# Kernel optimization log

Measured on AMD Instinct MI355X. Metric: run time of the kernel, lower is better.

## Reference

```python
"""Hybrid decoder trunk (YOCO-style dual path): mLSTM self-decoder layers, then MoBA block-sparse cross-decoder layers.

Layers 0..N_A-1: x += mLSTM(RMSNorm(x)); x += ConvFFN(RMSNorm(x)).
After layer N_A-1 (including its ConvFFN), one shared K/V (QK-normed, partial-rotary K, per-block key means)
is computed from the residual stream and reused by every later layer.
Layers N_A..DEPTH-1: x += MoBA(own Q, shared K/V); x += ConvFFN(RMSNorm(x)).
Input x: (BATCH, SEQ, D_MODEL) float32. Output: (BATCH, SEQ, D_MODEL).
"""
import jax, jax.numpy as jnp
from jax import lax

D_MODEL = 1024
BATCH = 1
SEQ = 16384
DEPTH = 4

N_A = DEPTH // 2
N_B = DEPTH - N_A
M_HEADS = 4
M_DQK = 128
M_DV = D_MODEL // M_HEADS
M_CHUNK = 64
M_SPLITS = [M_HEADS * M_DQK, 2 * M_HEADS * M_DQK, 2 * M_HEADS * M_DQK + M_HEADS * M_DV,
            2 * M_HEADS * M_DQK + 2 * M_HEADS * M_DV, 2 * M_HEADS * M_DQK + 2 * M_HEADS * M_DV + M_HEADS]
M_IN = 2 * M_HEADS * M_DQK + 2 * M_HEADS * M_DV + 2 * M_HEADS
A_HEADS = 8
A_DH = D_MODEL // A_HEADS
ROT_DIM = A_DH // 4
ROPE_THETA = 500000.0
MOBA_BLOCK = 256
MOBA_TOPK = 3
Q_BLOCK = 128
D_FF = 2816
CONV_W = 3
EPS = 1e-6


def rmsnorm(x, g):
    xf = x.astype(jnp.float32)
    y = xf * lax.rsqrt(jnp.mean(xf * xf, axis=-1, keepdims=True) + EPS)
    return (y * g.astype(jnp.float32)).astype(x.dtype)


def rope_tables(s_len):
    pos = jnp.arange(s_len, dtype=jnp.float32)
    inv = ROPE_THETA ** (-jnp.arange(0, ROT_DIM, 2, dtype=jnp.float32) / ROT_DIM)
    ang = pos[:, None] * inv[None, :]
    return jnp.cos(ang), jnp.sin(ang)


def apply_partial_rope(t, cos, sin):
    half = ROT_DIM // 2
    t1, t2, rest = t[..., :half], t[..., half:ROT_DIM], t[..., ROT_DIM:]
    c = cos[None, :, None, :].astype(t.dtype)
    s = sin[None, :, None, :].astype(t.dtype)
    return jnp.concatenate([t1 * c - t2 * s, t2 * c + t1 * s, rest], axis=-1)


def mlstm_chunkwise(q, k, v, i_pre, f_pre):
    b_, s_, h_, dk = q.shape
    nc = s_ // M_CHUNK

    def to_chunks(t):
        t = t.astype(jnp.float32).reshape((b_, nc, M_CHUNK, h_) + t.shape[3:])
        return jnp.moveaxis(jnp.moveaxis(t, 1, 0), 3, 2)

    qc, kc, vc = to_chunks(q), to_chunks(k), to_chunks(v)
    ic = to_chunks(i_pre)
    lfc = to_chunks(jax.nn.log_sigmoid(f_pre.astype(jnp.float32)))
    tri = jnp.tril(jnp.ones((M_CHUNK, M_CHUNK), dtype=bool))

    def step(carry, inp):
        c_st, n_st, m_st = carry
        qb, kb, vb, ib, lfb = inp
        bcum = jnp.cumsum(lfb, axis=-1)
        dmat = jnp.where(tri, bcum[..., :, None] - bcum[..., None, :] + ib[..., None, :], -jnp.inf)
        inter = bcum + m_st[..., None]
        m_t = jnp.maximum(inter, jnp.max(dmat, axis=-1))
        w_inter = jnp.exp(inter - m_t)
        s = jnp.einsum('bhtd,bhsd->bhts', qb, kb) * jnp.exp(dmat - m_t[..., None])
        num = w_inter[..., None] * jnp.einsum('bhtd,bhde->bhte', qb, c_st) + jnp.einsum('bhts,bhse->bhte', s, vb)
        den = w_inter * jnp.einsum('bhtd,bhd->bht', qb, n_st) + jnp.sum(s, axis=-1)
        h = num / jnp.maximum(jnp.abs(den), jnp.exp(-m_t))[..., None]
        b_last = bcum[..., -1]
        g = b_last[..., None] - bcum + ib
        m_new = jnp.maximum(b_last + m_st, jnp.max(g, axis=-1))
        decay = jnp.exp(b_last + m_st - m_new)
        wk = jnp.exp(g - m_new[..., None])[..., None] * kb
        c_new = decay[..., None, None] * c_st + jnp.einsum('bhsd,bhse->bhde', wk, vb)
        n_new = decay[..., None] * n_st + jnp.sum(wk, axis=-2)
        return (c_new, n_new, m_new), h

    dv = v.shape[-1]
    init = (jnp.zeros((b_, h_, dk, dv), jnp.float32), jnp.zeros((b_, h_, dk), jnp.float32),
            jnp.zeros((b_, h_), jnp.float32))
    _, hs = lax.scan(step, init, (qc, kc, vc, ic, lfc))
    return jnp.transpose(hs, (1, 0, 3, 2, 4)).reshape(b_, s_, h_, dv)


def mlstm_mixer(x, norm_g, w_in, b_gates, h_norm_g, w_out):
    b_, s_, _ = x.shape
    u = rmsnorm(x, norm_g) @ w_in
    q, k, v, o, gi, gf = jnp.split(u, M_SPLITS, axis=-1)
    q = q.reshape(b_, s_, M_HEADS, M_DQK) * (M_DQK ** -0.5)
    k = k.reshape(b_, s_, M_HEADS, M_DQK)
    v = v.reshape(b_, s_, M_HEADS, M_DV)
    i_pre = gi.astype(jnp.float32) + b_gates[0]
    f_pre = gf.astype(jnp.float32) + b_gates[1]
    h = mlstm_chunkwise(q, k, v, i_pre, f_pre)
    h = rmsnorm(h, h_norm_g.reshape(M_HEADS, M_DV)).reshape(b_, s_, M_HEADS * M_DV)
    h = h * jax.nn.sigmoid(o.astype(jnp.float32))
    return h.astype(x.dtype) @ w_out


def conv_ffn(x, norm_g, w_up, conv_w, conv_b, w_down):
    s_ = x.shape[1]
    u = rmsnorm(x, norm_g) @ w_up
    up = jnp.pad(u, ((0, 0), (CONV_W - 1, 0), (0, 0)))
    c = conv_b + up[:, 0:s_] * conv_w[0]
    for j in range(1, CONV_W):
        c = c + up[:, j:j + s_] * conv_w[j]
    val, gate = jnp.split(c, 2, axis=-1)
    return (jax.nn.silu(gate) * val) @ w_down


def shared_kv(x, norm_g, w_kv, k_norm_g, cos, sin):
    b_, s_, _ = x.shape
    kv = rmsnorm(x, norm_g) @ w_kv
    k, v = jnp.split(kv, 2, axis=-1)
    k = apply_partial_rope(rmsnorm(k.reshape(b_, s_, A_HEADS, A_DH), k_norm_g), cos, sin)
    v = v.reshape(b_, s_, A_HEADS, A_DH)
    nb = -(-s_ // MOBA_BLOCK)
    pad = nb * MOBA_BLOCK - s_
    k = jnp.pad(k, ((0, 0), (0, pad), (0, 0), (0, 0)))
    v = jnp.pad(v, ((0, 0), (0, pad), (0, 0), (0, 0)))
    kb = k.reshape(b_, nb, MOBA_BLOCK, A_HEADS, A_DH).transpose(0, 3, 1, 2, 4)
    vb = v.reshape(b_, nb, MOBA_BLOCK, A_HEADS, A_DH).transpose(0, 3, 1, 2, 4)
    kmean = jnp.mean(kb.astype(jnp.float32), axis=3).astype(kb.dtype)
    return kb, vb, kmean


def moba_mixer(x, norm_g, w_q, q_norm_g, w_o, kb, vb, kmean, cos, sin):
    b_, s_, _ = x.shape
    q = (rmsnorm(x, norm_g) @ w_q).reshape(b_, s_, A_HEADS, A_DH)
    q = apply_partial_rope(rmsnorm(q, q_norm_g), cos, sin) * (A_DH ** -0.5)
    q = q.transpose(0, 2, 1, 3)
    nb = kb.shape[2]
    n_topk = min(MOBA_TOPK, nb)
    bidx = jnp.arange(b_)[:, None, None, None]
    hidx = jnp.arange(A_HEADS)[None, :, None, None]
    n_sel = n_topk * MOBA_BLOCK

    def attend_block(qi):
        start = qi * Q_BLOCK
        cur = start // MOBA_BLOCK
        qb = lax.dynamic_slice_in_dim(q, start, Q_BLOCK, axis=2)
        gate = jnp.einsum('bhqd,bhnd->bhqn', qb, kmean).astype(jnp.float32)
        gate = jnp.where(jnp.arange(nb) < cur, gate, -jnp.inf)
        _, sel = lax.top_k(gate, n_topk)
        sel_valid = jnp.arange(n_topk) < cur
        kg = kb[bidx, hidx, sel]
        vg = vb[bidx, hidx, sel]
        l_sel = jnp.einsum('bhqd,bhqjkd->bhqjk', qb, kg).astype(jnp.float32)
        l_sel = jnp.where(sel_valid[:, None], l_sel, -jnp.inf).reshape(b_, A_HEADS, Q_BLOCK, n_sel)
        ko = lax.dynamic_index_in_dim(kb, cur, axis=2, keepdims=False)
        vo = lax.dynamic_index_in_dim(vb, cur, axis=2, keepdims=False)
        l_own = jnp.einsum('bhqd,bhkd->bhqk', qb, ko).astype(jnp.float32)
        qpos = start + jnp.arange(Q_BLOCK)
        kpos = cur * MOBA_BLOCK + jnp.arange(MOBA_BLOCK)
        l_own = jnp.where(kpos[None, :] <= qpos[:, None], l_own, -jnp.inf)
        p = jax.nn.softmax(jnp.concatenate([l_sel, l_own], axis=-1), axis=-1).astype(vb.dtype)
        p_sel = p[..., :n_sel].reshape(b_, A_HEADS, Q_BLOCK, n_topk, MOBA_BLOCK)
        p_own = p[..., n_sel:]
        return jnp.einsum('bhqjk,bhqjkd->bhqd', p_sel, vg) + jnp.einsum('bhqk,bhkd->bhqd', p_own, vo)

    o = lax.map(attend_block, jnp.arange(s_ // Q_BLOCK))
    o = o.transpose(1, 0, 3, 2, 4).reshape(b_, s_, A_HEADS * A_DH)
    return o @ w_o


def setup_inputs(seed: int = 0) -> dict:
    key = jax.random.key(seed)
    ks = jax.random.split(key, 20)
    f32 = jnp.float32

    def w(k, shape, fan_in, scale=1.0):
        return jax.random.normal(k, shape, f32) * (scale * fan_in ** -0.5)

    def gain(k, shape):
        return 1.0 + 0.05 * jax.random.normal(k, shape, f32)

    res_scale = (2 * DEPTH) ** -0.5
    gate_base = jnp.stack([jnp.zeros((M_HEADS,), f32), jnp.linspace(3.0, 6.0, M_HEADS, dtype=f32)])
    return {
        'x': jax.random.normal(ks[0], (BATCH, SEQ, D_MODEL), f32),
        'a_norm': gain(ks[1], (N_A, D_MODEL)),
        'a_w_in': w(ks[2], (N_A, D_MODEL, M_IN), D_MODEL),
        'a_b_gates': gate_base[None] + 0.1 * jax.random.normal(ks[3], (N_A, 2, M_HEADS), f32),
        'a_h_norm': gain(ks[4], (N_A, M_HEADS * M_DV)),
        'a_w_out': w(ks[5], (N_A, D_MODEL, D_MODEL), D_MODEL, res_scale),
        'kv_norm': gain(ks[6], (D_MODEL,)),
        'w_kv': w(ks[7], (D_MODEL, 2 * D_MODEL), D_MODEL),
        'k_norm': gain(ks[8], (A_DH,)),
        'b_norm': gain(ks[9], (N_B, D_MODEL)),
        'b_w_q': w(ks[10], (N_B, D_MODEL, D_MODEL), D_MODEL),
        'b_q_norm': gain(ks[11], (N_B, A_DH)),
        'b_w_o': w(ks[12], (N_B, D_MODEL, D_MODEL), D_MODEL, res_scale),
        'f_norm': gain(ks[13], (DEPTH, D_MODEL)),
        'f_w_up': w(ks[14], (DEPTH, D_MODEL, 2 * D_FF), D_MODEL),
        'f_conv_w': w(ks[15], (DEPTH, CONV_W, 2 * D_FF), CONV_W),
        'f_conv_b': 0.02 * jax.random.normal(ks[16], (DEPTH, 2 * D_FF), f32),
        'f_w_down': w(ks[17], (DEPTH, D_FF, D_MODEL), D_FF, res_scale),
    }


def reference(x, a_norm, a_w_in, a_b_gates, a_h_norm, a_w_out, kv_norm, w_kv, k_norm,
              b_norm, b_w_q, b_q_norm, b_w_o, f_norm, f_w_up, f_conv_w, f_conv_b, f_w_down):
    cos, sin = rope_tables(x.shape[1])
    h = x
    kb = vb = kmean = None
    for l in range(DEPTH):
        if l < N_A:
            h = h + mlstm_mixer(h, a_norm[l], a_w_in[l], a_b_gates[l], a_h_norm[l], a_w_out[l])
        else:
            j = l - N_A
            h = h + moba_mixer(h, b_norm[j], b_w_q[j], b_q_norm[j], b_w_o[j], kb, vb, kmean, cos, sin)
        h = h + conv_ffn(h, f_norm[l], f_w_up[l], f_conv_w[l], f_conv_b[l], f_w_down[l])
        if l == N_A - 1:
            kb, vb, kmean = shared_kv(h, kv_norm, w_kv, k_norm, cos, sin)
    return h
```

## Files before the change

### kernel.hip

```cpp
#include <hip/hip_runtime.h>
#include <cstdio>
#include <cstdint>

#define MIXERS 2
#define DUP 0
#define REPS(k) ((DUP) == (k) ? 2 : 1)
#ifndef PROBE
#define PROBE 0
#endif

namespace pg8 {
#define PG8_LAS __attribute__((address_space(3)))
typedef unsigned short bf16_t;
typedef short bf16x8 __attribute__((ext_vector_type(8)));
typedef float f32x4 __attribute__((ext_vector_type(4)));
typedef unsigned u32x4 __attribute__((ext_vector_type(4)));
typedef unsigned u32x2 __attribute__((ext_vector_type(2)));
constexpr int BM = 256, BK = 64, HALF = 128, HTB = HALF * BK * 2, STAGE_BYTES = 8 * HTB, NXCD = 8, WGM = 8;

__host__ __device__ __forceinline__ int lds_byte(int r, int c) { const int st = (r >> 4) * 2 + (c >> 5), rr = r & 15, cc = c & 31, ob = rr * 64 + cc * 2; return st * 1024 + (ob ^ (((ob >> 9) & 1) << 5)); }
__host__ __device__ __forceinline__ void stage_rc(int b, int& R, int& C) { const int st = b / 1024, sb = b % 1024, swz = sb ^ (((sb >> 9) & 1) << 5); R = (st >> 1) * 16 + swz / 64; C = (st & 1) * 32 + (swz % 64) / 2; }
__host__ __device__ __forceinline__ int perm32(int rho) { const int n = rho >> 4, i = rho & 15; return 8 * (i >> 2) + 4 * n + (i & 3); }

struct Unit { int pm, pn; };
struct Gemm { const bf16_t* A; const bf16_t* Bt; int M, N, K, a_rows; };

struct StaticOrder {
    int nM, nN, nwg, G, c;
    __host__ __device__ void init(int M, int N, int G_, int c_) { nM = M / BM; nN = N / BM; nwg = nM * nN; G = G_; c = c_; }
    __host__ __device__ bool next(int i, Unit& u) const {
        const long L = (long)i * G + c; if (L >= nwg) return false;
        int wgid = (int)L; { const int q = nwg / NXCD, r = nwg % NXCD, xcd = wgid % NXCD, off = wgid / NXCD; wgid = (xcd < r ? xcd * (q + 1) : r * (q + 1) + (xcd - r) * q) + off; }
        const int nig = WGM * nN, gid = wgid / nig, fm = gid * WGM, gsz = (nM - fm) < WGM ? (nM - fm) : WGM;
        u.pm = fm + ((wgid % nig) % gsz); u.pn = (wgid % nig) / gsz; return true;
    }
    __device__ __forceinline__ void a_ready(const Unit&) const {}
    __device__ __forceinline__ void done(const Unit&) const {}
};

__device__ __forceinline__ float sh_idx(float v, int src) { return __builtin_bit_cast(float, __builtin_amdgcn_ds_bpermute(src << 2, __builtin_bit_cast(int, v))); }
__device__ __forceinline__ float sh_xor(float v, int o, int lane) { return sh_idx(v, lane ^ o); }
template <int CTRL, int ROWMASK = 0xf> __device__ __forceinline__ float dpp_add(float v) { return v + __builtin_bit_cast(float, __builtin_amdgcn_update_dpp(0, __builtin_bit_cast(int, v), CTRL, ROWMASK, 0xf, true)); }
__device__ __forceinline__ float half_sum_hi(float v) { v = dpp_add<0xB1>(v); v = dpp_add<0x4E>(v); v = dpp_add<0x141>(v); v = dpp_add<0x140>(v); return dpp_add<0x142, 0xA>(v); }
__device__ __forceinline__ float oct_sum(float v) { v = dpp_add<0xB1>(v); v = dpp_add<0x4E>(v); return dpp_add<0x141>(v); }
typedef float f32x2n __attribute__((ext_vector_type(2)));
typedef __bf16 bf16x2n __attribute__((ext_vector_type(2)));
__device__ __forceinline__ unsigned cvt_pk_bf16n(float lo, float hi) { unsigned r; asm volatile("s_nop 0\n\tv_cvt_pk_bf16_f32 %0, %1, %2" : "=v"(r) : "v"(lo), "v"(hi)); return r; }
__device__ __forceinline__ unsigned cvt_pk_bf16(float lo, float hi) { unsigned r; asm volatile("v_cvt_pk_bf16_f32 %0, %1, %2" : "=v"(r) : "v"(lo), "v"(hi)); return r; }
__device__ __forceinline__ float rstd4(const float* ss4, int row) { const f32x4 p = *(const f32x4*)(ss4 + (size_t)row * 4); return rsqrtf(((p[0] + p[1]) + (p[2] + p[3])) * (1.0f / 1024.0f) + 1e-6f); }
#define EPI_BAR() do { asm volatile("s_waitcnt lgkmcnt(0)" ::: "memory"); __builtin_amdgcn_s_barrier(); asm volatile("" ::: "memory"); } while (0)

constexpr int TT = 16384, DD = 1024;
constexpr float NEPS = 1e-6f;

struct EpiRes {
    static constexpr bool PERM = true;
    bf16_t* hb; float* ss; float* fout;
    __device__ __forceinline__ void operator()(f32x4 (&acc)[2][2][4][2], const Unit& u, int wr, int wc, int fr_, int fq_, PG8_LAS unsigned char* el, int wid, int lane_) const {
        int ln_ = lane_; asm volatile("" : "+v"(ln_)); const int lane = ln_, fr = ln_ & 15, fq = ln_ >> 4; (void)fr_; (void)fq_;
        u32x4 pre[2][4][2];
#pragma unroll
        for (int ai = 0; ai < 2; ++ai)
#pragma unroll
            for (int m = 0; m < 4; ++m)
#pragma unroll
                for (int bj = 0; bj < 2; ++bj) pre[ai][m][bj] = *(const u32x4*)(hb + (size_t)(u.pm * BM + ai * HALF + wr * 64 + m * 16 + fr) * DD + u.pn * BM + bj * HALF + wc * 32 + 8 * fq);
#pragma unroll
        for (int ai = 0; ai < 2; ++ai)
#pragma unroll
            for (int m = 0; m < 4; ++m) {
                const int row = u.pm * BM + ai * HALF + wr * 64 + m * 16 + fr; float s = 0.f;
#pragma unroll
                for (int bj = 0; bj < 2; ++bj) {
                    const size_t off = (size_t)row * DD + u.pn * BM + bj * HALF + wc * 32 + 8 * fq;
                    const u32x4 p = pre[ai][m][bj];
                    f32x4 v0 = acc[ai][bj][m][0], v1 = acc[ai][bj][m][1];
                    v0[0] += __builtin_bit_cast(float, p[0] << 16); v0[1] += __builtin_bit_cast(float, p[0] & 0xffff0000u); v0[2] += __builtin_bit_cast(float, p[1] << 16); v0[3] += __builtin_bit_cast(float, p[1] & 0xffff0000u);
                    v1[0] += __builtin_bit_cast(float, p[2] << 16); v1[1] += __builtin_bit_cast(float, p[2] & 0xffff0000u); v1[2] += __builtin_bit_cast(float, p[3] << 16); v1[3] += __builtin_bit_cast(float, p[3] & 0xffff0000u);
                    if (fout) { *(f32x4*)(fout + off) = v0; *(f32x4*)(fout + off + 4) = v1; }
                    u32x4 w; w.x = cvt_pk_bf16(v0[0], v0[1]); w.y = cvt_pk_bf16(v0[2], v0[3]); w.z = cvt_pk_bf16(v1[0], v1[1]); w.w = cvt_pk_bf16(v1[2], v1[3]);
                    *(u32x4*)(hb + off) = w;
                    s += (v0[0] * v0[0] + v0[1] * v0[1]) + (v0[2] * v0[2] + v0[3] * v0[3]) + (v1[0] * v1[0] + v1[1] * v1[1]) + (v1[2] * v1[2] + v1[3] * v1[3]);
                }
                s += sh_xor(s, 16, lane); s += sh_xor(s, 32, lane);
                if (fq == 0) ((PG8_LAS float*)el)[(ai * HALF + wr * 64 + m * 16 + fr) * 4 + wc] = s;
            }
        EPI_BAR();
        { const int tid2 = wid * 64 + lane;
          if (ss && tid2 < 256) { const f32x4 p = *(const PG8_LAS f32x4*)((PG8_LAS float*)el + tid2 * 4); ss[(size_t)(u.pm * BM + tid2) * 4 + u.pn] = (p[0] + p[1]) + (p[2] + p[3]); } }
        EPI_BAR();
    }
};

struct EpiConv {
    static constexpr bool PERM = true;
    bf16_t* act; const float* ss; const float* cw; const float* cb;
    static __device__ __forceinline__ float ror1(float v) { return __builtin_bit_cast(float, __builtin_amdgcn_update_dpp(0, __builtin_bit_cast(int, v), 0x121, 0xf, 0xf, false)); }
    static __device__ __forceinline__ float ror2(float v) { return __builtin_bit_cast(float, __builtin_amdgcn_update_dpp(0, __builtin_bit_cast(int, v), 0x122, 0xf, 0xf, false)); }
    __device__ __forceinline__ void operator()(f32x4 (&acc)[2][2][4][2], const Unit& u, int wr, int wc, int fr_, int fq_, PG8_LAS unsigned char* el, int wid, int lane_) const {
        int ln_ = lane_; asm volatile("" : "+v"(ln_)); const int lane = ln_, fr = ln_ & 15, fq = ln_ >> 4; (void)lane; (void)fr_; (void)fq_;
        const int t0 = u.pm * 254 - 2;
        const int cl = wc * 32 + 8 * fq;
        float rs[2][4]; f32x4 cp[2][2][4];
#pragma unroll
        for (int ai = 0; ai < 2; ++ai)
#pragma unroll
            for (int m = 0; m < 4; ++m) { const int t = t0 + ai * HALF + wr * 64 + m * 16 + fr; rs[ai][m] = (t >= 0 && t < TT) ? rstd4(ss, t) : 0.f; }
#pragma unroll
        for (int n = 0; n < 2; ++n)
#pragma unroll
            for (int bj = 0; bj < 2; ++bj) { const int scol = (bj ? 2816 : 0) + u.pn * HALF + cl + 4 * n;
                cp[n][bj][0] = *(const f32x4*)(cw + scol); cp[n][bj][1] = *(const f32x4*)(cw + 5632 + scol); cp[n][bj][2] = *(const f32x4*)(cw + 2 * 5632 + scol); cp[n][bj][3] = *(const f32x4*)(cb + scol); }
#pragma unroll
        for (int ai = 0; ai < 2; ++ai)
#pragma unroll
            for (int m = 0; m < 4; ++m)
#pragma unroll
                for (int bj = 0; bj < 2; ++bj)
#pragma unroll
                    for (int n = 0; n < 2; ++n) acc[ai][bj][m][n] = acc[ai][bj][m][n] * rs[ai][m];
        PG8_LAS float* X = (PG8_LAS float*)el;
#pragma unroll
        for (int ai = 0; ai < 2; ++ai) { const int B = 2 * ai + wr;
            if (B < 3 && fr >= 14) {
#pragma unroll
                for (int bj = 0; bj < 2; ++bj)
#pragma unroll
                    for (int n = 0; n < 2; ++n) *(PG8_LAS f32x4*)(X + (B * 2 + (fr - 14)) * 256 + bj * HALF + cl + 4 * n) = acc[ai][bj][3][n];
            } }
        EPI_BAR();
#pragma unroll
        for (int n = 0; n < 2; ++n) {
#pragma unroll
            for (int bj = 0; bj < 2; ++bj) {
                const f32x4 w0 = cp[n][bj][0], w1 = cp[n][bj][1], w2 = cp[n][bj][2], bb = cp[n][bj][3];
#pragma unroll
                for (int ai = 0; ai < 2; ++ai) {
                    const int B = 2 * ai + wr;
                    f32x4 p1 = (f32x4){0.f, 0.f, 0.f, 0.f}, p2 = p1;
                    if (B > 0) { const f32x4 e0 = *(const PG8_LAS f32x4*)(X + ((B - 1) * 2 + 0) * 256 + bj * HALF + cl + 4 * n), e1 = *(const PG8_LAS f32x4*)(X + ((B - 1) * 2 + 1) * 256 + bj * HALF + cl + 4 * n);
                        p1 = e1; p2 = (fr == 0) ? e0 : e1; }
#pragma unroll
                    for (int m = 0; m < 4; ++m) {
                        f32x4 cur = acc[ai][bj][m][n]; f32x4 s1, s2;
                        asm volatile("" : "+v"(cur));
#pragma unroll
                        for (int i = 0; i < 4; ++i) { s1[i] = ror1(cur[i]); s2[i] = ror2(cur[i]); }
                        const f32x4 q1 = (fr >= 1) ? s1 : p1, q2 = (fr >= 2) ? s2 : p2;
                        f32x4 res = bb + w0 * q2 + w1 * q1 + w2 * cur;
                        asm volatile("" : "+v"(res), "+v"(s1), "+v"(s2));
                        acc[ai][bj][m][n] = res;
                        p1 = s1; p2 = s2;
                    }
                }
            }
        }
#pragma unroll
        for (int ai = 0; ai < 2; ++ai)
#pragma unroll
            for (int m = 0; m < 4; ++m) {
                const int r = ai * HALF + wr * 64 + m * 16 + fr, t = t0 + r;
                u32x4 w; float a[8];
#pragma unroll
                for (int n = 0; n < 2; ++n)
#pragma unroll
                    for (int i = 0; i < 4; ++i) { const float v = acc[ai][0][m][n][i], g = acc[ai][1][m][n][i]; a[4 * n + i] = v * g * __builtin_amdgcn_rcpf(1.0f + __builtin_amdgcn_exp2f(-1.4426950408889634f * g)); }
                w.x = cvt_pk_bf16(a[0], a[1]); w.y = cvt_pk_bf16(a[2], a[3]); w.z = cvt_pk_bf16(a[4], a[5]); w.w = cvt_pk_bf16(a[6], a[7]);
                if (r >= 2 && t < TT) *(u32x4*)(act + (size_t)t * 2816 + u.pn * HALF + cl) = w;
            }
        EPI_BAR();
    }
};


struct EpiIn {
    static constexpr bool PERM = true;
    bf16_t* q; bf16_t* k; bf16_t* og; const float* ss;
    __device__ __forceinline__ void operator()(f32x4 (&acc)[2][2][4][2], const Unit& u, int wr, int wc, int fr_, int fq_, PG8_LAS unsigned char* el, int wid, int lane_) const {
        int ln_ = lane_; asm volatile("" : "+v"(ln_)); const int lane = ln_, fr = ln_ & 15, fq = ln_ >> 4; (void)lane; (void)fr_; (void)fq_;
        bf16_t* dst; int ldc, c0; float sc;
        if (u.pn < 2) { dst = q; ldc = 512; c0 = 256 * u.pn; sc = 0.08838834764831845f; }
        else { dst = og; ldc = 1024; c0 = 256 * (u.pn - 2); sc = 1.f; }
#pragma unroll
        for (int ai = 0; ai < 2; ++ai)
#pragma unroll
            for (int m = 0; m < 4; ++m) {
                const int row = u.pm * BM + ai * HALF + wr * 64 + m * 16 + fr;
                const float rs = rstd4(ss, row) * sc;
#pragma unroll
                for (int bj = 0; bj < 2; ++bj) {
                    const f32x4 v0 = acc[ai][bj][m][0] * rs, v1 = acc[ai][bj][m][1] * rs;
                    u32x4 w; w.x = cvt_pk_bf16(v0[0], v0[1]); w.y = cvt_pk_bf16(v0[2], v0[3]); w.z = cvt_pk_bf16(v1[0], v1[1]); w.w = cvt_pk_bf16(v1[2], v1[3]);
                    *(u32x4*)(dst + (size_t)row * ldc + c0 + bj * HALF + wc * 32 + 8 * fq) = w;
                }
            }
    }
};
struct EpiInT {
    static constexpr bool PERM = true;
    bf16_t* o; const float* ss; int nrows, ch; const float* wgt;
    __device__ __forceinline__ void operator()(f32x4 (&acc)[2][2][4][2], const Unit& u, int wr, int wc, int fr_, int fq_, PG8_LAS unsigned char* el, int wid, int lane_) const {
        int ln_ = lane_; asm volatile("" : "+v"(ln_)); const int lane = ln_, fr = ln_ & 15, fq = ln_ >> 4; (void)lane; (void)fr_; (void)fq_;
#pragma unroll
        for (int bj = 0; bj < 2; ++bj) {
            const int t = u.pn * BM + bj * HALF + wc * 32 + 8 * fq;
            f32x4 r0, r1;
#pragma unroll
            for (int i = 0; i < 4; ++i) { r0[i] = rstd4(ss, t + i); r1[i] = rstd4(ss, t + 4 + i); }
            if (wgt && u.pm >= 2) { const float* wp = wgt + (size_t)(u.pm - 2) * TT + t; r0 = r0 * *(const f32x4*)wp; r1 = r1 * *(const f32x4*)(wp + 4); }
#pragma unroll
            for (int ai = 0; ai < 2; ++ai)
#pragma unroll
                for (int m = 0; m < 4; ++m) {
                    const int row = u.pm * BM + ai * HALF + wr * 64 + m * 16 + fr;
                    const f32x4 v0 = acc[ai][bj][m][0] * r0, v1 = acc[ai][bj][m][1] * r1;
                    u32x4 w; w.x = cvt_pk_bf16(v0[0], v0[1]); w.y = cvt_pk_bf16(v0[2], v0[3]); w.z = cvt_pk_bf16(v1[0], v1[1]); w.w = cvt_pk_bf16(v1[2], v1[3]);
                    if (ch) {
                        *(u32x4*)(o + ((((size_t)(t >> 6) * 96 + (row >> 4)) * 2 + ((t >> 5) & 1)) * 512 + (((t >> 3) & 3) * 16 + (row & 15)) * 8)) = w; }
                    else {
                        const int kb = t >> 8, key = t & 255;
                        *(u32x4*)(o + ((((size_t)(kb * 8 + (row >> 7)) * 4 + ((row >> 5) & 3)) * 16 + (key >> 4)) * 512 + (((key >> 3) & 1) * 32 + (row & 31)) * 8)) = w; }
                }
        }
    }
};


struct EpiQK {
    static constexpr bool PERM = false;
    bf16_t* o; const float* ss; const float* gain; const float* rope; float* kmean; float oscale; int kfrag;
    __device__ __forceinline__ void operator()(f32x4 (&acc)[2][2][4][2], const Unit& u, int wr, int wc, int fr_, int fq_, PG8_LAS unsigned char* el, int wid, int lane_) const {
        int ln_ = lane_; asm volatile("" : "+v"(ln_)); const int lane = ln_, fr = ln_ & 15, fq = ln_ >> 4; (void)lane; (void)fr_; (void)fq_;
        PG8_LAS float* P = (PG8_LAS float*)el;
        PG8_LAS float* KS = (PG8_LAS float*)(el + 8192);
#pragma unroll
        for (int ai = 0; ai < 2; ++ai)
#pragma unroll
            for (int m = 0; m < 4; ++m) {
                const int rl = ai * HALF + wr * 64 + m * 16 + fr;
                const float rs = rstd4(ss, u.pm * BM + rl);
#pragma unroll
                for (int bj = 0; bj < 2; ++bj) {
                    const f32x4 x0 = acc[ai][bj][m][0] * rs, x1 = acc[ai][bj][m][1] * rs;
                    acc[ai][bj][m][0] = x0; acc[ai][bj][m][1] = x1;
                    float s = (x0[0] * x0[0] + x0[1] * x0[1]) + (x0[2] * x0[2] + x0[3] * x0[3]) + (x1[0] * x1[0] + x1[1] * x1[1]) + (x1[2] * x1[2] + x1[3] * x1[3]);
                    s += sh_xor(s, 16, lane); s += sh_xor(s, 32, lane);
                    if (fq == 0) P[(rl * 2 + bj) * 4 + wc] = s;
                }
            }
        EPI_BAR();
#pragma unroll
        for (int bj = 0; bj < 2; ++bj) {
            const f32x4 g0 = *(const f32x4*)(gain + 32 * wc + 4 * fq), g1 = *(const f32x4*)(gain + 32 * wc + 16 + 4 * fq);
            f32x4 cs0 = (f32x4){0.f, 0.f, 0.f, 0.f}, cs1 = cs0;
            const int head = 2 * u.pn + bj;
#pragma unroll
            for (int ai = 0; ai < 2; ++ai)
#pragma unroll
                for (int m = 0; m < 4; ++m) {
                    const int rl = ai * HALF + wr * 64 + m * 16 + fr, row = u.pm * BM + rl;
                    const f32x4 p = *(const PG8_LAS f32x4*)(P + (rl * 2 + bj) * 4);
                    const float rn = rsqrtf(((p[0] + p[1]) + (p[2] + p[3])) * (1.0f / 128.0f) + NEPS);
                    f32x4 y0 = acc[ai][bj][m][0] * rn * g0, y1 = acc[ai][bj][m][1] * rn * g1;
                    if (wc == 0) { const f32x4 c = *(const f32x4*)(rope + (size_t)row * 16 + 4 * fq), sn = *(const f32x4*)(rope + (size_t)TT * 16 + (size_t)row * 16 + 4 * fq);
                        const f32x4 t0 = y0 * c - y1 * sn, t1 = y1 * c + y0 * sn; y0 = t0; y1 = t1; }
                    cs0 += y0; cs1 += y1;
                    y0 = y0 * oscale; y1 = y1 * oscale;
                    u32x2 w0, w1; w0.x = cvt_pk_bf16(y0[0], y0[1]); w0.y = cvt_pk_bf16(y0[2], y0[3]); w1.x = cvt_pk_bf16(y1[0], y1[1]); w1.y = cvt_pk_bf16(y1[2], y1[3]);
                    if (!kfrag) { bf16_t* op = o + (size_t)row * DD + head * 128 + 32 * wc + 4 * fq; *(u32x2*)op = w0; *(u32x2*)(op + 16) = w1; }
                    else {
                        bf16_t* op = o + ((((size_t)((row >> 8) * 8 + head) * 8 + ((row >> 5) & 7)) * 8 + 2 * wc) * 512 + ((fq >> 1) * 32 + (row & 31)) * 8 + 4 * (fq & 1));
                        *(u32x2*)op = w0; *(u32x2*)(op + 512) = w1; }
                    asm volatile("" ::: "memory");
                }
            if (kmean) {
#pragma unroll
                for (int i = 0; i < 4; ++i) {
#pragma unroll
                    for (int o2 = 1; o2 < 16; o2 <<= 1) { cs0[i] += sh_xor(cs0[i], o2, lane); cs1[i] += sh_xor(cs1[i], o2, lane); }
                }
                if (fr == 0) { *(PG8_LAS f32x4*)(KS + (wr * 2 + bj) * 128 + 32 * wc + 4 * fq) = cs0; *(PG8_LAS f32x4*)(KS + (wr * 2 + bj) * 128 + 32 * wc + 16 + 4 * fq) = cs1; }
            }
        }
        EPI_BAR();
        if (kmean) {
            const int tid2 = wid * 64 + lane;
            if (tid2 < 256) { const int bj = tid2 >> 7, d = tid2 & 127;
                kmean[((size_t)(2 * u.pn + bj) * 64 + u.pm) * 128 + d] = (KS[bj * 128 + d] + KS[(2 + bj) * 128 + d]) * (1.0f / 256.0f); }
            EPI_BAR();
        }
    }
};

template <class Epi, class Sched, bool ALIGN_EPI = false, bool SP2 = false>
__device__ __forceinline__ void gemm_phase(PG8_LAS unsigned char* lds, PG8_LAS unsigned char* elds, const Gemm g, const Sched& S, const Epi& E) {
    int tid_ = threadIdx.x; asm volatile("" : "+v"(tid_)); const int tid = tid_, wid = __builtin_amdgcn_readfirstlane(tid >> 6), lane = tid & 63, wr = wid >> 2, wc = wid & 3, fr = lane & 15, fq = lane >> 4;
    const int K = g.K, nt = K / BK;
    float zf_ = 0.f; asm volatile("" : "+v"(zf_)); const f32x4 z4_ = {zf_, zf_, zf_, zf_};
    unsigned voffA[2], voffB[2];
#pragma unroll
    for (int i = 0; i < 2; ++i) { int R, C; stage_rc(tid * 16 + i * 8192, R, C); const int Rb = Epi::PERM ? ((R & ~31) + perm32(R & 31)) : R;
        voffA[i] = (unsigned)(R * K + C) * 2u; voffB[i] = (unsigned)(Rb * K + C) * 2u; }
    const size_t kstep = (size_t)(BK * 2);
    const size_t hstep = (size_t)HALF * K * 2;
    const size_t tstep = 2 * hstep; const size_t tstepA = (size_t)g.a_rows * K * 2;
    const unsigned ldsw = (unsigned)wid * 1024u;
    const int aoff = lds_byte(wr * 64 + fr, fq * 8), boff = lds_byte(wc * 32 + fr, fq * 8);
#define PG8_SA(b, h) (((b) * 2 + (h)) * HTB)
#define PG8_SB(b, h) ((4 + (b) * 2 + (h)) * HTB)
#define PG8_STAGE(bufoff, gbase, voff) do { _Pragma("unroll") for (int _i = 0; _i < 2; ++_i) \
        __builtin_amdgcn_global_load_lds((const unsigned*)((const char*)(gbase) + (voff)[_i]), (PG8_LAS unsigned*)(lds + (bufoff) + ldsw + _i * 8192), 16, 0, 0); } while (0)
#define PG8_LDA(dst, b, h) do { _Pragma("unroll") for (int m = 0; m < 4; ++m) _Pragma("unroll") for (int k = 0; k < 2; ++k) dst[m][k] = *(const PG8_LAS bf16x8*)(lds + PG8_SA(b, h) + aoff + m * 2048 + k * 1024); } while (0)
#define PG8_LDB(dst, b, h) do { _Pragma("unroll") for (int n = 0; n < 2; ++n) _Pragma("unroll") for (int k = 0; k < 2; ++k) dst[n][k] = *(const PG8_LAS bf16x8*)(lds + PG8_SB(b, h) + boff + n * 2048 + k * 1024); } while (0)
#define PG8_MMA(ai, bj, At, Bt) do { __builtin_amdgcn_s_setprio(1); _Pragma("unroll") for (int m = 0; m < 4; ++m) _Pragma("unroll") for (int n = 0; n < 2; ++n) _Pragma("unroll") for (int k = 0; k < 2; ++k) \
        acc[ai][bj][m][n] = __builtin_amdgcn_mfma_f32_16x16x32_bf16(Bt[n][k], At[m][k], acc[ai][bj][m][n], 0, 0, 0); __builtin_amdgcn_s_setprio(0); } while (0)
#define PG8_WAIT_V(n) asm volatile("s_waitcnt vmcnt(" #n ")" ::: "memory")
#define PG8_WAIT_L(n) asm volatile("s_waitcnt lgkmcnt(" #n ")" ::: "memory")
#define PG8_BAR __builtin_amdgcn_s_barrier()
#define PG8_SCHED __builtin_amdgcn_sched_barrier(0)
    Unit cur, nxt; int ui = 0;
    if (!S.next(0, cur)) return;
    f32x4 acc[2][2][4][2];
#pragma unroll
    for (int a = 0; a < 2; ++a)
#pragma unroll
        for (int b = 0; b < 2; ++b)
#pragma unroll
            for (int m = 0; m < 4; ++m)
#pragma unroll
                for (int n = 0; n < 2; ++n) acc[a][b][m][n] = z4_;
    bf16x8 At[4][2], B0[2][2], B1[2][2];
    const char* cA = (const char*)g.A + (size_t)cur.pm * tstepA; const char* cB = (const char*)g.Bt + (size_t)cur.pn * tstep;
    S.a_ready(cur);
    if constexpr (SP2) {
        PG8_STAGE(PG8_SB(0, 0), cB, voffB); PG8_STAGE(PG8_SB(0, 1), cB + hstep, voffB); PG8_STAGE(PG8_SA(0, 0), cA, voffA); PG8_STAGE(PG8_SA(0, 1), cA + hstep, voffA);
        if (wr == 1) PG8_BAR;
        PG8_WAIT_V(2); PG8_BAR;
        PG8_STAGE(PG8_SB(1, 0), cB + kstep, voffB); PG8_STAGE(PG8_SA(1, 0), cA + kstep, voffA); PG8_STAGE(PG8_SB(1, 1), cB + hstep + kstep, voffB);
        PG8_WAIT_V(6); PG8_BAR;
    } else {
        PG8_STAGE(PG8_SB(0, 0), cB, voffB); PG8_STAGE(PG8_SA(0, 0), cA, voffA); PG8_STAGE(PG8_SB(0, 1), cB + hstep, voffB); PG8_STAGE(PG8_SA(0, 1), cA + hstep, voffA);
        if (wr == 1) PG8_BAR;
        PG8_WAIT_V(4); PG8_BAR;
        PG8_STAGE(PG8_SB(1, 0), cB + kstep, voffB); PG8_STAGE(PG8_SA(1, 0), cA + kstep, voffA); PG8_STAGE(PG8_SB(1, 1), cB + hstep + kstep, voffB);
        PG8_WAIT_V(6); PG8_BAR;
    }
    for (;;) {
        const bool has_next = S.next(ui + 1, nxt);
        const char* nA = has_next ? (const char*)g.A + (size_t)nxt.pm * tstepA : cA; const char* nB = has_next ? (const char*)g.Bt + (size_t)nxt.pn * tstep : cB;
        for (int t = 0; t < nt; t += 2) {
            const bool last = (t == nt - 2);
            const char* a1 = cA + (size_t)(t + 1) * kstep;
            const char* a2 = last ? nA : cA + (size_t)(t + 2) * kstep; const char* b2 = last ? nB : cB + (size_t)(t + 2) * kstep;
            const char* a3 = a2 + kstep; const char* b3 = b2 + kstep;
            if (last && has_next) S.a_ready(nxt);
            if constexpr (SP2) {
            PG8_LDB(B0, 0, 0); PG8_LDB(B1, 0, 1); PG8_SCHED; PG8_LDA(At, 0, 0); PG8_STAGE(PG8_SA(1, 1), a1 + hstep, voffA);
            PG8_WAIT_V(8); PG8_WAIT_L(0); PG8_BAR; PG8_MMA(0, 0, At, B0); PG8_MMA(0, 1, At, B1); PG8_BAR; PG8_SCHED;
            PG8_LDA(At, 0, 1); PG8_STAGE(PG8_SB(0, 0), b2, voffB); PG8_STAGE(PG8_SB(0, 1), b2 + hstep, voffB); PG8_STAGE(PG8_SA(0, 0), a2, voffA);
            PG8_WAIT_V(8); PG8_WAIT_L(0); PG8_BAR; PG8_MMA(1, 0, At, B0); PG8_MMA(1, 1, At, B1); PG8_BAR; PG8_SCHED;
            PG8_LDB(B0, 1, 0); PG8_LDB(B1, 1, 1); PG8_SCHED; PG8_LDA(At, 1, 0); PG8_STAGE(PG8_SA(0, 1), a2 + hstep, voffA);
            PG8_WAIT_V(8); PG8_WAIT_L(0); PG8_BAR; PG8_MMA(0, 0, At, B0); PG8_MMA(0, 1, At, B1); PG8_BAR; PG8_SCHED;
            PG8_LDA(At, 1, 1); PG8_STAGE(PG8_SB(1, 0), b3, voffB); PG8_STAGE(PG8_SB(1, 1), b3 + hstep, voffB); PG8_STAGE(PG8_SA(1, 0), a3, voffA);
            PG8_WAIT_V(8); PG8_WAIT_L(0); PG8_BAR; PG8_MMA(1, 0, At, B0); PG8_MMA(1, 1, At, B1); PG8_BAR; PG8_SCHED;
            } else {
            PG8_LDB(B0, 0, 0); PG8_SCHED; PG8_LDA(At, 0, 0); PG8_STAGE(PG8_SA(1, 1), a1 + hstep, voffA);
            PG8_WAIT_L(8); PG8_BAR; PG8_WAIT_L(0); PG8_MMA(0, 0, At, B0); PG8_BAR; PG8_SCHED;
            PG8_LDB(B1, 0, 1); PG8_STAGE(PG8_SB(0, 0), b2, voffB);
            PG8_BAR; PG8_WAIT_L(0); PG8_MMA(0, 1, At, B1); PG8_BAR;
            PG8_LDA(At, 0, 1); PG8_STAGE(PG8_SA(0, 0), a2, voffA);
            PG8_BAR; PG8_WAIT_L(0); PG8_MMA(1, 0, At, B0); PG8_BAR; PG8_SCHED;
            PG8_STAGE(PG8_SB(0, 1), b2 + hstep, voffB);
            PG8_WAIT_V(6); PG8_BAR; PG8_MMA(1, 1, At, B1); PG8_BAR;
            PG8_LDB(B0, 1, 0); PG8_SCHED; PG8_LDA(At, 1, 0); PG8_STAGE(PG8_SA(0, 1), a2 + hstep, voffA);
            PG8_WAIT_L(8); PG8_BAR; PG8_WAIT_L(0); PG8_MMA(0, 0, At, B0); PG8_BAR; PG8_SCHED;
            PG8_LDB(B1, 1, 1); PG8_STAGE(PG8_SB(1, 0), b3, voffB);
            PG8_BAR; PG8_WAIT_L(0); PG8_MMA(0, 1, At, B1); PG8_BAR;
            PG8_LDA(At, 1, 1); PG8_STAGE(PG8_SA(1, 0), a3, voffA);
            PG8_BAR; PG8_WAIT_L(0); PG8_MMA(1, 0, At, B0); PG8_BAR; PG8_SCHED;
            PG8_STAGE(PG8_SB(1, 1), b3 + hstep, voffB);
            PG8_WAIT_V(6); PG8_BAR; PG8_MMA(1, 1, At, B1); PG8_BAR;
            }
        }
        if constexpr (ALIGN_EPI) { if (wr == 0) PG8_BAR; }
        { E(acc, cur, wr, wc, fr, fq, elds, wid, lane); S.done(cur); }
        if (!has_next) break;
#pragma unroll
        for (int a = 0; a < 2; ++a)
#pragma unroll
            for (int b = 0; b < 2; ++b)
#pragma unroll
                for (int m = 0; m < 4; ++m)
#pragma unroll
                    for (int n = 0; n < 2; ++n) acc[a][b][m][n] = z4_;
        cur = nxt; cA = nA; cB = nB; ++ui;
        if constexpr (ALIGN_EPI) { if (wr == 1) PG8_BAR; }
    }
    PG8_WAIT_V(0);
    if constexpr (!ALIGN_EPI) { if (wr == 0) PG8_BAR; }
    PG8_BAR;
#undef PG8_SA
#undef PG8_SB
#undef PG8_STAGE
#undef PG8_LDA
#undef PG8_LDB
#undef PG8_MMA
#undef PG8_WAIT_V
#undef PG8_WAIT_L
#undef PG8_BAR
#undef PG8_SCHED
}
}


#define GAS __attribute__((address_space(1)))
#define LAS __attribute__((address_space(3)))
typedef unsigned short bf16;
typedef unsigned v4u __attribute__((ext_vector_type(4)));
typedef float f32x4 __attribute__((ext_vector_type(4)));
typedef short bf16x8 __attribute__((ext_vector_type(8)));

constexpr int NWAVES = 8;
constexpr int T = 16384, D = 1024, FF = 2816, FF2 = 5632, MIN_ = 3080;
constexpr size_t MiB = 1u << 20;
constexpr size_t WS_CTL = 0, CTL_ZERO_BYTES = 2 * MiB;
constexpr size_t WS_SS = 64 * 1024;
constexpr size_t WS_WINR = 2 * MiB;
constexpr size_t WS_WINT = 10 * MiB;
constexpr size_t WS_WOUT = 16 * MiB;
constexpr size_t WS_WK = 20 * MiB, WS_WV = 22 * MiB;
constexpr size_t WS_WQ = 24 * MiB;
constexpr size_t WS_WO = 28 * MiB;
constexpr size_t WS_WUP = 32 * MiB;
constexpr size_t WS_WDN = 76 * MiB;
constexpr size_t WS_WG = 98 * MiB;
constexpr size_t WS_ROPE = 99 * MiB;
constexpr size_t WS_HB = 101 * MiB;
constexpr size_t HB_ROW0 = 2 * 2048;
constexpr size_t WS_ACT = 135 * MiB;
constexpr size_t WS_CT = 135 * MiB;
constexpr size_t WS_MQ = 199 * MiB;
constexpr size_t WS_BCUM = 215 * MiB, WS_IG = WS_BCUM + 256 * 1024, WS_WGT = WS_IG + 256 * 1024, WS_DECAY = WS_WGT + 256 * 1024;
constexpr size_t WS_NCT = 217 * MiB;
constexpr size_t WS_ONES = 221 * MiB;
constexpr size_t WS_MK = 223 * MiB;
constexpr size_t WS_OG = 239 * MiB;
constexpr size_t WS_KVT = 271 * MiB;
constexpr size_t WS_HG = 319 * MiB;
constexpr size_t WS_XK = 223 * MiB;
constexpr size_t WS_XVT = 255 * MiB;
constexpr size_t WS_KMEAN = 287 * MiB;
constexpr size_t WS_AQ = 288 * MiB;
constexpr size_t WS_LIST = 320 * MiB;
constexpr size_t WS_ML = 337 * MiB;
constexpr size_t WS_PO = 135 * MiB, WS_PO2 = 340 * MiB;
constexpr int PO_SPLIT = 14336;
constexpr int TRI = 516096;
constexpr size_t WS_GCNT = 1536 * 1024;
constexpr size_t WS_END = 352 * MiB;
constexpr int CW_BAR = 4096;
constexpr int RING_BYTES = 131072, EPI_OFF = RING_BYTES + 1024, LDS_BYTES = 163840, MISC_OFF = LDS_BYTES - 256;

#define LDS_WAIT() asm volatile("s_waitcnt lgkmcnt(0)" ::: "memory")
__device__ __forceinline__ unsigned f2bf(float f) { unsigned u = __builtin_bit_cast(unsigned, f); return (u + 0x7fffu + ((u >> 16) & 1u)) >> 16; }
__device__ __forceinline__ unsigned pk2(float lo, float hi) { return f2bf(lo) | (f2bf(hi) << 16); }

#define XB_TMO      128
#define XB_XCNT(j)  (256  + 64 * (j))
#define XB_XSUB(j)  (1280 + 64 * (j))
#define XB_XGEN(j)  (2304 + 64 * (j))
#define XB_TOP      3328
#define XB_TOPGEN   3392
#define XCD_BAR_WORDS 3456
#define XB_SPIN_CAP (1u << 18)
__device__ __forceinline__ unsigned xb_ld(unsigned* p)              { return __hip_atomic_load(p, __ATOMIC_RELAXED, __HIP_MEMORY_SCOPE_AGENT); }
__device__ __forceinline__ unsigned xb_add(unsigned* p, unsigned v) { return __hip_atomic_fetch_add(p, v, __ATOMIC_RELAXED, __HIP_MEMORY_SCOPE_AGENT); }
__device__ __forceinline__ unsigned xb_xcc_id() { return (unsigned)__builtin_amdgcn_s_getreg((3 << 11) | 20) & 0xFu; }
#define XB_SPIN(cond, bar) do { unsigned _sp = 0; while (cond) { __builtin_amdgcn_s_sleep(1); \
    if ((++_sp & 255u) == 0u) { if (xb_ld(&(bar)[XB_TMO])) break; if (_sp > XB_SPIN_CAP) { atomicAdd(&(bar)[XB_TMO], 1u); break; } } } } while (0)
struct XcdBarrier { unsigned* bar; unsigned x; volatile LAS unsigned* st; };
__device__ __forceinline__ XcdBarrier xcd_barrier_post(unsigned* bar, volatile LAS unsigned* st) {
    XcdBarrier b; b.bar = bar; b.x = xb_xcc_id(); b.st = st;
    if (threadIdx.x == 0) (void)xb_add(&bar[XB_XCNT(b.x)], 1u);
    return b;
}
__device__ __forceinline__ void xcd_barrier_complete(unsigned* bar, unsigned x, unsigned& nloc, unsigned& nx) {
    const unsigned G = gridDim.x * gridDim.y * gridDim.z;
    unsigned sum, cnt, mine, sp = 0u;
    for (;;) {
        sum = 0u; cnt = 0u; mine = 0u;
#pragma unroll
        for (unsigned j = 0; j < 16; ++j) { const unsigned c = xb_ld(&bar[XB_XCNT(j)]); sum += c; cnt += (c > 0u) ? 1u : 0u; mine = (j == x) ? c : mine; }
        if (sum == G) break;
        __builtin_amdgcn_s_sleep(1);
        if ((++sp & 255u) == 0u) { if (xb_ld(&bar[XB_TMO])) break; if (sp > XB_SPIN_CAP) { atomicAdd(&bar[XB_TMO], 1u); break; } }
    }
    nloc = mine > 0u ? mine : 1u; nx = cnt > 0u ? cnt : 1u;
}
__device__ __forceinline__ void xcd_barrier(const XcdBarrier& b) {
    asm volatile("s_waitcnt vmcnt(0)" ::: "memory");
    __syncthreads();
    if (threadIdx.x == 0) {
        unsigned* bar = b.bar;
        __builtin_amdgcn_s_waitcnt(0);
        unsigned nloc = b.st[0], nx = b.st[1];
        if (nloc == 0u) { xcd_barrier_complete(bar, b.x, nloc, nx); b.st[0] = nloc; b.st[1] = nx; }
        const unsigned old = xb_add(&bar[XB_XSUB(b.x)], 1u);
        const unsigned gen = old / nloc;
        if (old + 1u == (gen + 1u) * nloc) {
            __builtin_amdgcn_fence(__ATOMIC_RELEASE, "agent");
            asm volatile("s_waitcnt vmcnt(0)" ::: "memory");
            const unsigned og = xb_add(&bar[XB_TOP], 1u);
            const unsigned tg = og / nx;
            if (og + 1u == (tg + 1u) * nx) xb_add(&bar[XB_TOPGEN], 1u);
            else XB_SPIN(xb_ld(&bar[XB_TOPGEN]) == tg, bar);
            __builtin_amdgcn_fence(__ATOMIC_ACQUIRE, "agent");
            xb_add(&bar[XB_XGEN(b.x)], 1u);
            asm volatile("s_waitcnt vmcnt(0)" ::: "memory");
        } else {
            XB_SPIN(xb_ld(&bar[XB_XGEN(b.x)]) == gen, bar);
            __builtin_amdgcn_fence(__ATOMIC_ACQUIRE, "agent");
            asm volatile("s_waitcnt vmcnt(0)" ::: "memory");
        }
    }
    __syncthreads();
}

using pg8::sh_idx; using pg8::sh_xor; using pg8::half_sum_hi; using pg8::oct_sum;
__device__ __forceinline__ float wave_sum(float v, int lane) {
#pragma unroll
    for (int o = 1; o < 64; o <<= 1) v += sh_xor(v, o, lane);
    return v;
}
__device__ __forceinline__ void transpose_item(const float* W, int ldw, int k0, int n0, const float* gain, bf16* WT, int Kd, int d0, bf16* WT2, int d1, LAS float* scr, int lane) {
    float v_[32], g_[32];
#pragma unroll
    for (int i = 0; i < 32; ++i) { const int kk = 2 * i + (lane >> 5); v_[i] = W[(size_t)(k0 + kk) * ldw + n0 + (lane & 31)]; g_[i] = gain ? gain[k0 + kk] : 1.0f; }
#pragma unroll
    for (int i = 0; i < 32; ++i) { const int kk = 2 * i + (lane >> 5); scr[kk * 33 + (lane & 31)] = v_[i] * g_[i]; }
    LDS_WAIT(); asm volatile("" ::: "memory");
    const int c = lane & 7;
#pragma unroll
    for (int j = 0; j < 4; ++j) { const int n = (lane >> 3) + 8 * j; const LAS float* s = scr + (8 * c) * 33 + n;
        v4u o; o.x = pk2(s[0 * 33], s[1 * 33]); o.y = pk2(s[2 * 33], s[3 * 33]); o.z = pk2(s[4 * 33], s[5 * 33]); o.w = pk2(s[6 * 33], s[7 * 33]);
        *(GAS v4u*)(WT + (size_t)(d0 + n) * Kd + k0 + 8 * c) = o;
        if (WT2) *(GAS v4u*)(WT2 + (size_t)(d1 + n) * Kd + k0 + 8 * c) = o; }
    LDS_WAIT(); asm volatile("" ::: "memory");
}


typedef float f32x16 __attribute__((ext_vector_type(16)));
__device__ __forceinline__ float bf2f(unsigned short v) { return __builtin_bit_cast(float, (unsigned)v << 16); }
__device__ __forceinline__ float log_sigmoidf(float f) { return fminf(f, 0.f) - log1pf(expf(-fabsf(f))); }

__device__ __forceinline__ void mlstm_gates_item(LAS unsigned char* L, int c, const bf16* hbr, const float* wg, const float* ssn, const float* bg,
                                                 float* BCUM, float* IG, float* WGT, float* DECAY, bf16* WROW) {
    int tid_ = threadIdx.x; asm volatile("" : "+v"(tid_)); const int tid = tid_, lane = tid & 63, wave = __builtin_amdgcn_readfirstlane(tid >> 6); (void)tid; (void)lane; (void)wave;
    LAS float* Gs = (LAS float*)L;
    float w[16][8];
#pragma unroll
    for (int j = 0; j < 2; ++j)
#pragma unroll
        for (int i = 0; i < 8; ++i) { const int k = 8 * lane + 512 * j + i; const f32x4 a = *(const f32x4*)(wg + k * 8), b = *(const f32x4*)(wg + k * 8 + 4);
            w[8 * j + i][0] = a[0]; w[8 * j + i][1] = a[1]; w[8 * j + i][2] = a[2]; w[8 * j + i][3] = a[3]; w[8 * j + i][4] = b[0]; w[8 * j + i][5] = b[1]; w[8 * j + i][6] = b[2]; w[8 * j + i][7] = b[3]; }
    for (int tt = 0; tt < 8; ++tt) {
        const int tl = wave * 8 + tt, t = 64 * c + tl;
        const GAS v4u* xr = (const GAS v4u*)(hbr + (size_t)t * D) + lane;
        float a8[8] = {0.f, 0.f, 0.f, 0.f, 0.f, 0.f, 0.f, 0.f};
#pragma unroll
        for (int j = 0; j < 2; ++j) { const v4u xv = xr[64 * j];
#pragma unroll
            for (int i = 0; i < 8; ++i) { const float xf = (i & 1) ? __builtin_bit_cast(float, xv[i >> 1] & 0xffff0000u) : __builtin_bit_cast(float, xv[i >> 1] << 16);
#pragma unroll
                for (int q = 0; q < 8; ++q) a8[q] += xf * w[8 * j + i][q]; } }
        const float rs = pg8::rstd4(ssn, t);
#pragma unroll
        for (int q = 0; q < 8; ++q) { const float v = wave_sum(a8[q], lane); if (lane == 0) Gs[tl * 8 + q] = v * rs; }
    }
    LDS_WAIT(); __syncthreads();
    if (wave < 4) {
        const int h = wave, t = 64 * c + lane;
        const float gi = Gs[lane * 8 + h] + bg[h], gf = Gs[lane * 8 + 4 + h] + bg[4 + h];
        float b = log_sigmoidf(gf);
#pragma unroll
        for (int o = 1; o < 64; o <<= 1) { const float v = sh_idx(b, lane - o); if (lane >= o) b += v; }
        const float bl = sh_idx(b, 63);
        BCUM[(size_t)h * T + t] = b; IG[(size_t)h * T + t] = gi; { const float wv_ = expf(bl - b + gi); WGT[(size_t)h * T + t] = wv_; WROW[(size_t)(c * 4 + h) * 64 + lane] = (bf16)f2bf(wv_); }
        if (lane == 63) DECAY[c * 4 + h] = expf(bl);
    }
    LDS_WAIT(); __syncthreads();
}

__device__ __forceinline__ bf16x8 scale_bf16x8(bf16x8 v, bf16x8 wv) {
    typedef unsigned u4 __attribute__((ext_vector_type(4)));
    const u4 u = __builtin_bit_cast(u4, v), w = __builtin_bit_cast(u4, wv); u4 o;
#pragma unroll
    for (int i = 0; i < 4; ++i)
        o[i] = pg8::cvt_pk_bf16(__builtin_bit_cast(float, u[i] << 16) * __builtin_bit_cast(float, w[i] << 16), __builtin_bit_cast(float, u[i] & 0xffff0000u) * __builtin_bit_cast(float, w[i] & 0xffff0000u));
    return __builtin_bit_cast(bf16x8, o);
}
__device__ __forceinline__ void mlstm_scan(const bf16* KVT, const float* DECAY, bf16* CT, bf16* NCT, const bf16* WROW, const bf16* ZROW, int G, bool probe_same = false) {
    int tid_ = threadIdx.x; asm volatile("" : "+v"(tid_)); const int tid = tid_, lane = tid & 63, wave = __builtin_amdgcn_readfirstlane(tid >> 6); (void)tid;
    bool active, ntask; int h, e0, d0;
    if (G == 256) { const int x = (int)blockIdx.x & 7, cu = (int)blockIdx.x >> 3; h = x >> 1;
        if (wave < 2) { const int k = wave * 32 + cu; active = true; ntask = false; e0 = (x & 1) * 128 + (k >> 3) * 16; d0 = (k & 7) * 16; }
        else { active = (wave == 2) && ((x & 1) == 0) && (cu < 8); ntask = true; e0 = 0; d0 = (cu & 7) * 16; }
    } else { const int gw = wave * G + (int)blockIdx.x; active = gw < 544; ntask = gw >= 512;
        if (!ntask) { h = gw >> 7; e0 = ((gw >> 3) & 15) * 16; d0 = (gw & 7) * 16; } else { const int q = gw - 512; h = (q >> 3) & 3; e0 = 0; d0 = (q & 7) * 16; } }
    if (probe_same) { h = 0; e0 = 0; d0 = 0; }
    if (active) {
        const int fr = lane & 15, fq = lane >> 4;
        const bf16* arow = KVT + (size_t)((h * 8 + (d0 >> 4)) * 2) * 512 + lane * 8;
        const bf16* brow = ntask ? ((fr == 0 ? WROW + h * 64 : ZROW) + 8 * fq) : (KVT + (size_t)((32 + h * 16 + (e0 >> 4)) * 2) * 512 + lane * 8);
        bf16* crow = ntask ? (NCT + ((size_t)h * 16 + fr) * 128 + d0 + 4 * fq) : (CT + ((size_t)(h * 8 + (e0 >> 5)) * 8 + (d0 >> 4)) * 512 + ((fq >> 1) * 32 + (e0 & 16) + fr) * 8 + 4 * (fq & 1));
        const size_t cstep = probe_same ? (size_t)0 : (ntask ? (size_t)4 * 16 * 128 : (size_t)4 * 256 * 128);
        const float* drow = DECAY + h;
        const size_t bstep = ntask ? (fr == 0 ? (size_t)256 : (size_t)0) : (size_t)1536 * 64;
        constexpr int P = 8;
        bf16x8 sa[P][2], sb[P][2]; float sd[P];
        const char* pa = (const char*)arow; const char* pb = (const char*)brow; const size_t b2off = ntask ? 64 : 1024;     const char* pd = (const char*)(DECAY + h); char* pc = (char*)crow;
        const size_t astep = (size_t)1536 * 64 * 2, bstepb = bstep * 2, cstepb = cstep * 2;
#define SC_LD16(dst, ptr, OFF) asm volatile("global_load_dwordx4 %0, %1, off offset:" #OFF : "=&v"(dst) : "v"(ptr) : "memory")
#define SC_LD4(dst, ptr) asm volatile("global_load_dword %0, %1, off" : "=&v"(dst) : "v"(ptr) : "memory")
#define SC_LOADS(j) do { SC_LD16(sa[j][0], pa, 0); SC_LD16(sa[j][1], pa, 1024); { const char* pb2_ = pb + b2off; SC_LD16(sb[j][0], pb, 0); SC_LD16(sb[j][1], pb2_, 0); } SC_LD4(sd[j], pd); pa += astep; pb += bstepb; pd += 16; } while (0)
#pragma unroll
        for (int j = 0; j < P; ++j) { float dm_; SC_LD4(dm_, pd); SC_LOADS(j); }
        f32x4 acc = (f32x4){0.f, 0.f, 0.f, 0.f};
        for (int c0 = 0; c0 < 256; c0 += P) {
#pragma unroll
            for (int j = 0; j < P; ++j) {
                asm volatile("s_waitcnt vmcnt(42)" : "+v"(sa[j][0]), "+v"(sa[j][1]), "+v"(sb[j][0]), "+v"(sb[j][1]), "+v"(sd[j]) :: "memory");
                { typedef unsigned u2 __attribute__((ext_vector_type(2))); u2 o; o.x = pg8::cvt_pk_bf16(acc[0], acc[1]); o.y = pg8::cvt_pk_bf16(acc[2], acc[3]);
                  if (!probe_same) asm volatile("global_store_dwordx2 %0, %1, off" :: "v"(pc), "v"(o) : "memory"); else { float dm2_; asm volatile("global_load_dword %0, %1, off" : "=&v"(dm2_) : "v"(pd), "v"(o) : "memory"); }
                  pc += cstepb; }
                acc = acc * sd[j];
                acc = __builtin_amdgcn_mfma_f32_16x16x32_bf16(sa[j][0], sb[j][0], acc, 0, 0, 0);
                acc = __builtin_amdgcn_mfma_f32_16x16x32_bf16(sa[j][1], sb[j][1], acc, 0, 0, 0);
                asm volatile("" : "+v"(acc));
                SC_LOADS(j);
            }
        }
        asm volatile("s_waitcnt vmcnt(0)" ::: "memory");
#undef SC_LD16
#undef SC_LD4
#undef SC_LOADS
    }
}

constexpr int M3_BUF = 36864;
constexpr int M3_QS = 0, M3_KS = 17408, M3_BC = 35840, M3_IG = 36096, M3_NV = 36352;
constexpr int M3_SS = 73728, M3_DQ = 82944, M3_DSP = 83200, M3_OS = 83968  ;
__device__ __forceinline__ void mlstm_out_phase(LAS unsigned char* L, int G, const bf16* Q, const bf16* K, const bf16* KVT, const bf16* CT, const bf16* NCT,
                                                const float* BCUM, const float* WGT, const bf16* OG, const float* hn, bf16* HG) {
    int tid_ = threadIdx.x; asm volatile("" : "+v"(tid_)); const int tid = tid_, lane = tid & 63, wave = __builtin_amdgcn_readfirstlane(tid >> 6);
    const int r = lane & 31, hh = lane >> 5;
    LAS float* dq = (LAS float*)(L + M3_DQ); LAS float* dsp = (LAS float*)(L + M3_DSP); LAS float* OS = (LAS float*)(L + M3_OS);
    int it = (int)blockIdx.x; if (it >= 1024) return;
    bf16x8 ctf[8], vtf[4]; v4u ogf[4]; v4u qk[4]; float sm = 0.f;
#define M3_LD_CT(c_, h_) do { const bf16* ctp = CT + (((size_t)((c_) * 4 + (h_)) * 8 + wave) * 8) * 512 + lane * 8; _Pragma("unroll") for (int kk = 0; kk < 8; ++kk) ctf[kk] = *(const bf16x8*)(ctp + 512 * kk); } while (0)
#define M3_LD_VT(c_, h_) do { const bf16* vtp = KVT + (((size_t)(c_) * 96 + 32 + (h_) * 16 + 2 * wave + (r >> 4)) * 2) * 512 + (hh * 16 + (r & 15)) * 8; _Pragma("unroll") for (int kk = 0; kk < 4; ++kk) vtf[kk] = *(const bf16x8*)(vtp + (kk >> 1) * 512 + (kk & 1) * 256); } while (0)
#define M3_LD_OG(c_, h_) do { const bf16* ogp = OG + (size_t)(64 * (c_) + (tid >> 3)) * 1024 + (h_) * 256 + 8 * (tid & 7); _Pragma("unroll") for (int k = 0; k < 4; ++k) ogf[k] = *(const GAS v4u*)(ogp + 64 * k); } while (0)
#define M3_LD_QK(c_, h_) do { _Pragma("unroll") for (int j = 0; j < 4; ++j) { const int i = tid + 512 * j, which = i >> 10, idx = i & 1023, row = idx >> 4, ch = idx & 15; \
            qk[j] = which ? *(const GAS v4u*)(KVT + (((size_t)(c_) * 96 + (h_) * 8) * 2) * 512 + idx * 8) : *(const GAS v4u*)(Q + (size_t)(64 * (c_) + row) * 512 + (h_) * 128 + ch * 8); } \
        if (tid < 64) sm = BCUM[(size_t)(h_) * T + 64 * (c_) + tid]; else if (tid < 128) sm = WGT[(size_t)(h_) * T + 64 * (c_) + tid - 64]; else if (tid < 256) sm = bf2f(NCT[(size_t)((c_) * 4 + (h_)) * 16 * 128 + tid - 128]); } while (0)
#define M3_ST_QK(B_) do { _Pragma("unroll") for (int j = 0; j < 4; ++j) { const int i = tid + 512 * j, which = i >> 10, idx = i & 1023, row = idx >> 4, ch = idx & 15; if (which) { const int bi_ = idx >> 6, lp_ = idx & 63; *(LAS v4u*)((B_) + M3_KS + (16 * (bi_ >> 1) + (lp_ & 15)) * 144 + (32 * (bi_ & 1) + 8 * (lp_ >> 4)) * 2) = qk[j]; } \
            else *(LAS v4u*)((B_) + row * 272 + ch * 16) = qk[j]; } \
        if (tid < 256) ((LAS float*)((B_) + M3_BC))[tid] = sm; } while (0)
    { const int c = it >> 2, h = it & 3; M3_LD_CT(c, h); M3_LD_VT(c, h); M3_LD_OG(c, h); M3_LD_QK(c, h); M3_ST_QK(L); }
    LDS_WAIT(); __syncthreads();
    int pb = 0;
    for (;;) {
        const int c = it >> 2, h = it & 3, t0 = 64 * c, itn = it + G; const bool has_next = itn < 1024; const int cn = itn >> 2, hn_ = itn & 3;
        LAS unsigned char* B = L + pb * M3_BUF; LAS unsigned char* Bn = L + (pb ^ 1) * M3_BUF;
        LAS float* bc = (LAS float*)(B + M3_BC); LAS float* ig = (LAS float*)(B + M3_IG); LAS float* nv = (LAS float*)(B + M3_NV);
        if (has_next) M3_LD_QK(cn, hn_);
        f32x16 O[2];
#pragma unroll
        for (int i = 0; i < 16; ++i) { O[0][i] = 0.f; O[1][i] = 0.f; }
#pragma unroll
        for (int kk = 0; kk < 8; ++kk) {
            const bf16x8 a0 = *(const LAS bf16x8*)(B + M3_QS + r * 272 + (16 * kk + 8 * hh) * 2), a1 = *(const LAS bf16x8*)(B + M3_QS + (32 + r) * 272 + (16 * kk + 8 * hh) * 2);
            O[0] = __builtin_amdgcn_mfma_f32_32x32x16_bf16(a0, ctf[kk], O[0], 0, 0, 0); O[1] = __builtin_amdgcn_mfma_f32_32x32x16_bf16(a1, ctf[kk], O[1], 0, 0, 0);
        }
        if (has_next) M3_LD_CT(cn, hn_);
        if (wave < 4) {
            const int tt = wave >> 1, s2 = wave & 1; f32x16 S;
#pragma unroll
            for (int i = 0; i < 16; ++i) S[i] = 0.f;
#pragma unroll
            for (int kk = 0; kk < 8; ++kk) {
                const bf16x8 a = *(const LAS bf16x8*)(B + M3_QS + (32 * tt + r) * 272 + (16 * kk + 8 * hh) * 2);
                typedef short v4i16_t __attribute__((ext_vector_type(4)));
                const int i16 = lane & 15, q4 = i16 >> 2, p4 = i16 & 3, blk = (lane >> 4) & 1;
                LAS unsigned char* tb = B + M3_KS + (16 * kk + 8 * hh + q4) * 144 + (32 * s2 + 16 * blk + 4 * p4) * 2;
                const v4i16_t lo = __builtin_amdgcn_ds_read_tr16_b64_v4i16((LAS v4i16_t*)tb), hi = __builtin_amdgcn_ds_read_tr16_b64_v4i16((LAS v4i16_t*)(tb + 4 * 144));
                const bf16x8 b = __builtin_shufflevector(lo, hi, 0, 1, 2, 3, 4, 5, 6, 7);
                S = __builtin_amdgcn_mfma_f32_32x32x16_bf16(a, b, S, 0, 0, 0);
            }
            const int s = 32 * s2 + r; const float ws = ig[s], bl = bc[63];
#pragma unroll
            for (int i = 0; i < 16; ++i) {
                const int t = 32 * tt + (i & 3) + 8 * (i >> 2) + 4 * hh;
                const float v = (s <= t) ? S[i] * __expf(bc[t] - bl) : 0.f;
                const float rsum = half_sum_hi(v * ws);
                if (r == 16) dsp[s2 * 64 + t] = rsum;
                *(LAS unsigned short*)(L + M3_SS + t * 144 + s * 2) = (unsigned short)f2bf(v);
            }
        } else {
            const int th = tid - 256, t = th >> 2, part = th & 3; float sum = 0.f;
#pragma unroll 8
            for (int d = 0; d < 32; ++d) sum += bf2f(*(const LAS unsigned short*)(B + M3_QS + t * 272 + (32 * part + d) * 2)) * nv[32 * part + d];
            sum = pg8::dpp_add<0xB1>(sum); sum = pg8::dpp_add<0x4E>(sum);
            if (part == 0) dq[t] = sum;
        }
        LDS_WAIT(); __syncthreads();
#pragma unroll
        for (int tt = 0; tt < 2; ++tt)
#pragma unroll
            for (int i = 0; i < 16; ++i) O[tt][i] *= __expf(bc[32 * tt + (i & 3) + 8 * (i >> 2) + 4 * hh]);
#pragma unroll
        for (int kk = 0; kk < 4; ++kk) {
            const bf16x8 a0 = *(const LAS bf16x8*)(L + M3_SS + r * 144 + (16 * kk + 8 * hh) * 2), a1 = *(const LAS bf16x8*)(L + M3_SS + (32 + r) * 144 + (16 * kk + 8 * hh) * 2);
            O[0] = __builtin_amdgcn_mfma_f32_32x32x16_bf16(a0, vtf[kk], O[0], 0, 0, 0); O[1] = __builtin_amdgcn_mfma_f32_32x32x16_bf16(a1, vtf[kk], O[1], 0, 0, 0);
        }
        if (has_next) M3_LD_VT(cn, hn_);
#pragma unroll
        for (int tt = 0; tt < 2; ++tt)
#pragma unroll
            for (int i = 0; i < 16; ++i) OS[(32 * tt + (i & 3) + 8 * (i >> 2) + 4 * hh) * 260 + 32 * wave + r] = O[tt][i];
        LDS_WAIT(); __syncthreads();
        {
            const int t = tid >> 3, part = tid & 7;
            const float den = __expf(bc[t]) * dq[t] + dsp[t] + dsp[64 + t];
            const float inv = __builtin_amdgcn_rcpf(fmaxf(fabsf(den), 1.0f));
            f32x4 v[8]; float ssq = 0.f;
#pragma unroll
            for (int k = 0; k < 8; ++k) { v[k] = *(const LAS f32x4*)(OS + t * 260 + 64 * (k >> 1) + 8 * part + 4 * (k & 1)) * inv; ssq += (v[k][0] * v[k][0] + v[k][1] * v[k][1]) + (v[k][2] * v[k][2] + v[k][3] * v[k][3]); }
            ssq = oct_sum(ssq);
            const float rsn = rsqrtf(ssq * (1.0f / 256.0f) + 1e-6f);
            const float* gp = hn + h * 256 + 8 * part;
            bf16* op = HG + (size_t)(t0 + t) * 1024 + h * 256 + 8 * part;
#pragma unroll
            for (int k = 0; k < 4; ++k) {
                const f32x4 g0 = *(const f32x4*)(gp + 64 * k), g1 = *(const f32x4*)(gp + 64 * k + 4);
                float o8[8];
#pragma unroll
                for (int x2 = 0; x2 < 4; ++x2) {
                    const float og0 = __builtin_bit_cast(float, ogf[k][x2] << 16), og1 = __builtin_bit_cast(float, ogf[k][x2] & 0xffff0000u);
                    const float a0 = (2 * x2 < 4) ? v[2 * k][2 * x2] : v[2 * k + 1][2 * x2 - 4], a1 = (2 * x2 + 1 < 4) ? v[2 * k][2 * x2 + 1] : v[2 * k + 1][2 * x2 + 1 - 4];
                    const float gg0 = (2 * x2 < 4) ? g0[2 * x2] : g1[2 * x2 - 4], gg1 = (2 * x2 + 1 < 4) ? g0[2 * x2 + 1] : g1[2 * x2 + 1 - 4];
                    o8[2 * x2] = a0 * rsn * gg0 * __builtin_amdgcn_rcpf(1.0f + __builtin_amdgcn_exp2f(-1.4426950408889634f * og0)); o8[2 * x2 + 1] = a1 * rsn * gg1 * __builtin_amdgcn_rcpf(1.0f + __builtin_amdgcn_exp2f(-1.4426950408889634f * og1)); }
                v4u w; w.x = pg8::cvt_pk_bf16(o8[0], o8[1]); w.y = pg8::cvt_pk_bf16(o8[2], o8[3]); w.z = pg8::cvt_pk_bf16(o8[4], o8[5]); w.w = pg8::cvt_pk_bf16(o8[6], o8[7]);
                *(GAS v4u*)(op + 64 * k) = w; }
        }
        if (has_next) { M3_LD_OG(cn, hn_); M3_ST_QK(Bn); }
        LDS_WAIT(); __syncthreads();
        if (!has_next) break;
        it = itn; pb ^= 1;
    }
#undef M3_LD_CT
#undef M3_LD_VT
#undef M3_LD_OG
#undef M3_LD_QK
#undef M3_ST_QK
}

constexpr int AT_QS = 0, AT_PS = 34816, AT_PM = 102400, AT_PSUM = 106496, AT_ENT = 110592, AT_W = 111104, AT_MX = 113152, AT_PRE = 113664  , AT_WT = 115744;
constexpr int GT_KH = 34816, GT_KL = 52224, GT_SC = 69632, GT_LCNT = 102912, GT_BASE = 103168;
__device__ __forceinline__ int list_off(int h, int b) { return h * TRI + b * T - 128 * b * (b + 1); }
__device__ __forceinline__ void moba_gate_phase(LAS unsigned char* L, int G, const bf16* AQ, const float* KMEAN, int* gcnt, int* LIST) {
    int tid_ = threadIdx.x; asm volatile("" : "+v"(tid_)); const int tid = tid_, lane = tid & 63, wave = __builtin_amdgcn_readfirstlane(tid >> 6);
    const int r = lane & 31, hh = lane >> 5;
    LAS int* LCNT = (LAS int*)(L + GT_LCNT); LAS int* BASE = (LAS int*)(L + GT_BASE); LAS float* SC = (LAS float*)(L + GT_SC);
    int h_loaded = -1;
    int it = (int)blockIdx.x;
    while (it < 1024 && (it >> 4) == 0) it += G;
    if (it >= 1024) return;
    v4u qn[4];
#pragma unroll
    for (int j = 0; j < 4; ++j) { const int i = tid + 512 * j, rl = i >> 4, ch = i & 15; qn[j] = *(const GAS v4u*)(AQ + (size_t)(128 * (it >> 3) + rl) * 1024 + (it & 7) * 128 + ch * 8); }
    for (;;) {
        const int qi = it >> 3, h = it & 7, cur = qi >> 1;
        int itn = it + G; const bool has_next = itn < 1024;
        if (h != h_loaded) {
            for (int i = tid; i < 64 * 128; i += 512) { const int bb = i >> 7, d = i & 127; const float v = KMEAN[((size_t)h * 64 + bb) * 128 + d];
                const unsigned hi = f2bf(v), lo = f2bf(v - bf2f((unsigned short)hi));
                *(LAS unsigned short*)(L + GT_KH + bb * 272 + d * 2) = (unsigned short)hi; *(LAS unsigned short*)(L + GT_KL + bb * 272 + d * 2) = (unsigned short)lo; }
            h_loaded = h; }
#pragma unroll
        for (int j = 0; j < 4; ++j) { const int i = tid + 512 * j, rl = i >> 4, ch = i & 15; *(LAS v4u*)(L + AT_QS + rl * 272 + ch * 16) = qn[j]; }
        if (tid < 64) LCNT[tid] = 0;
        LDS_WAIT(); __syncthreads();
        if (has_next) {
#pragma unroll
            for (int j = 0; j < 4; ++j) { const int i = tid + 512 * j, rl = i >> 4, ch = i & 15; qn[j] = *(const GAS v4u*)(AQ + (size_t)(128 * (itn >> 3) + rl) * 1024 + (itn & 7) * 128 + ch * 8); }
        }
        {   const int tt = wave >> 1, bt = wave & 1; f32x16 S;
#pragma unroll
            for (int i = 0; i < 16; ++i) S[i] = 0.f;
#pragma unroll
            for (int kk = 0; kk < 8; ++kk) {
                const bf16x8 a = *(const LAS bf16x8*)(L + AT_QS + (32 * tt + r) * 272 + (16 * kk + 8 * hh) * 2);
                const bf16x8 bh = *(const LAS bf16x8*)(L + GT_KH + (32 * bt + r) * 272 + (16 * kk + 8 * hh) * 2), bl = *(const LAS bf16x8*)(L + GT_KL + (32 * bt + r) * 272 + (16 * kk + 8 * hh) * 2);
                S = __builtin_amdgcn_mfma_f32_32x32x16_bf16(a, bh, S, 0, 0, 0); S = __builtin_amdgcn_mfma_f32_32x32x16_bf16(a, bl, S, 0, 0, 0);
            }
#pragma unroll
            for (int i = 0; i < 16; ++i) SC[(32 * tt + (i & 3) + 8 * (i >> 2) + 4 * hh) * 65 + 32 * bt + r] = S[i];
        }
        LDS_WAIT(); __syncthreads();
        int p0 = -1, p1 = -1, p2 = -1, l0 = 0, l1 = 0, l2 = 0; const int nsel = cur < 3 ? cur : 3;
        if (tid < 128) {
            float v0 = -INFINITY, v1 = -INFINITY, v2 = -INFINITY;
            for (int b = 0; b < cur; ++b) { const float sc = SC[tid * 65 + b];
                if (sc > v0) { v2 = v1; p2 = p1; v1 = v0; p1 = p0; v0 = sc; p0 = b; }
                else if (sc > v1) { v2 = v1; p2 = p1; v1 = sc; p1 = b; }
                else if (sc > v2) { v2 = sc; p2 = b; } }
            if (nsel > 0 && p0 >= 0) l0 = __hip_atomic_fetch_add(LCNT + p0, 1, __ATOMIC_RELAXED, __HIP_MEMORY_SCOPE_WORKGROUP);
            if (nsel > 1 && p1 >= 0) l1 = __hip_atomic_fetch_add(LCNT + p1, 1, __ATOMIC_RELAXED, __HIP_MEMORY_SCOPE_WORKGROUP);
            if (nsel > 2 && p2 >= 0) l2 = __hip_atomic_fetch_add(LCNT + p2, 1, __ATOMIC_RELAXED, __HIP_MEMORY_SCOPE_WORKGROUP);
        }
        LDS_WAIT(); __syncthreads();
        if (tid < cur) { const int n = LCNT[tid]; if (n > 0) BASE[tid] = __hip_atomic_fetch_add(gcnt + h * 64 + tid, n, __ATOMIC_RELAXED, __HIP_MEMORY_SCOPE_AGENT); }
        LDS_WAIT(); __syncthreads();
        if (tid < 128) { const int tg = (128 * qi + tid) << 2;
            if (nsel > 0 && p0 >= 0) LIST[list_off(h, p0) + BASE[p0] + l0] = tg | 0;
            if (nsel > 1 && p1 >= 0) LIST[list_off(h, p1) + BASE[p1] + l1] = tg | 1;
            if (nsel > 2 && p2 >= 0) LIST[list_off(h, p2) + BASE[p2] + l2] = tg | 2; }
        LDS_WAIT(); __syncthreads();
        if (!has_next) break;
        it = itn;
    }
}

constexpr int AP_QS0 = 0, AP_QS1 = 34816, AP_PS = 69632, AP_PM = 137216, AP_PSUM = 141312, AP_ENT0 = 145408, AP_ENT1 = 145920, AP_W = 146432, AP_MX = 148480, AP_PRE = 148992  , AP_WT = 151072;
struct AItem { int h, b, row0, nrows, qi; const int* list; bool valid; };
template <bool OWN>
__device__ __forceinline__ AItem attn_get(int k, int G, const LAS int* PRE, int total, const int* gcnt, const int* LIST) {
    AItem it; const int idx = (int)blockIdx.x + k * G;
    if (OWN) { it.valid = idx < 1024; it.qi = idx >> 3; it.h = idx & 7; it.b = it.qi >> 1; it.row0 = 128 * it.qi; it.nrows = 128; it.list = nullptr; }
    else {
        it.valid = idx < total; it.qi = 0; int lo = 0, hi = 512;
        if (it.valid) { while (hi - lo > 1) { const int mid = (lo + hi) >> 1; if (PRE[mid] <= idx) lo = mid; else hi = mid; } }
        const int hb = lo; it.h = hb >> 6; it.b = hb & 63; const int i = it.valid ? idx - PRE[hb] : 0, n = it.valid ? gcnt[hb] : 0;
        it.row0 = 128 * i; it.nrows = (n - 128 * i) < 128 ? (n - 128 * i) : 128; it.list = LIST + list_off(it.h, it.b);
    }
    return it;
}
template <bool OWN>
__device__ __forceinline__ void attn_phase(LAS unsigned char* L, int G, const int* gcnt, const int* LIST, const bf16* AQ, const bf16* XK, const bf16* XVT, bf16* PO, float* ML, bf16* AOUT, int tmask, int probe = 0) {
    int tid_ = threadIdx.x; asm volatile("" : "+v"(tid_)); const int tid = tid_, lane = tid & 63, wave = __builtin_amdgcn_readfirstlane(tid >> 6);
    const int r = lane & 31, hh = lane >> 5;
    LAS int* PRE = (LAS int*)(L + AP_PRE); LAS int* WT = (LAS int*)(L + AP_WT);
    LAS float* PM = (LAS float*)(L + AP_PM); LAS float* PSUM = (LAS float*)(L + AP_PSUM); LAS float* MX = (LAS float*)(L + AP_MX); LAS float* W = (LAS float*)(L + AP_W);
    int total = 0;
    if (!OWN) {
        int v = (gcnt[tid] + 127) >> 7;
#pragma unroll
        for (int o = 1; o < 64; o <<= 1) { const int u = __builtin_amdgcn_ds_bpermute((lane - o) << 2, v); if (lane >= o) v += u; }
        if (lane == 63) WT[wave] = v;
        LDS_WAIT(); __syncthreads();
        int add = 0;
#pragma unroll
        for (int w8 = 0; w8 < 8; ++w8) if (w8 < wave) add += WT[w8];
        PRE[tid + 1] = v + add; if (tid == 0) PRE[0] = 0;
        LDS_WAIT(); __syncthreads();
        total = PRE[512];
    }
    AItem cur = attn_get<OWN>(0, G, PRE, total, gcnt, LIST);
    if (!cur.valid) return;
    int pb = 0;
    {   LAS int* ENT = (LAS int*)(L + AP_ENT0);
        if (!OWN) { if (tid < 128) ENT[tid] = (tid < cur.nrows) ? cur.list[cur.row0 + tid] : -1; LDS_WAIT(); __syncthreads(); }
        for (int i = tid; i < 2048; i += 512) { const int rl = i >> 4, ch = i & 15; int t;
            if (OWN) t = cur.row0 + rl; else { const int e = ENT[rl]; t = e >= 0 ? (e >> 2) : 0; }
            const v4u v = *(const GAS v4u*)(AQ + (size_t)t * 1024 + cur.h * 128 + ch * 8); *(LAS v4u*)(L + AP_QS0 + rl * 272 + ch * 16) = v; }
        LDS_WAIT(); __syncthreads();
    }
    for (int k = 0; ; ++k) {
        const AItem nxt = attn_get<OWN>(k + 1, G, PRE, total, gcnt, LIST);
        const int h = (probe & 2) ? 0 : cur.h, b = (probe & 2) ? 0 : cur.b, qi = cur.qi, row0 = cur.row0;
        LAS unsigned char* Qc = L + (pb ? AP_QS1 : AP_QS0); LAS unsigned char* Qn = L + (pb ? AP_QS0 : AP_QS1);
        LAS int* ENT = (LAS int*)(L + (pb ? AP_ENT1 : AP_ENT0)); LAS int* ENTn = (LAS int*)(L + (pb ? AP_ENT0 : AP_ENT1));
        const int dt = wave & 3, tp = wave >> 2;
        bf16x8 kf[8], vf[16];
        {   const bf16* kp = XK + (((size_t)(b * 8 + h) * 8 + wave) * 8) * 512 + lane * 8;
#pragma unroll
            for (int kk = 0; kk < 8; ++kk) kf[kk] = *(const bf16x8*)(kp + 512 * kk);
            const bf16* vp = XVT + (((size_t)(b * 8 + h) * 4 + dt) * 16) * 512 + lane * 8;
#pragma unroll
            for (int kk = 0; kk < 16; ++kk) vf[kk] = *(const bf16x8*)(vp + 512 * kk);
        }
        int e_n = -1;
        if (!OWN && nxt.valid && tid < 128 && tid < nxt.nrows) e_n = nxt.list[nxt.row0 + tid];
        f32x16 S[4];
#pragma unroll
        for (int tq = 0; tq < 4; ++tq) {
#pragma unroll
            for (int i = 0; i < 16; ++i) S[tq][i] = 0.f;
#pragma unroll
            for (int kk = 0; kk < 8; ++kk) { const bf16x8 bq = *(const LAS bf16x8*)(Qc + (32 * tq + r) * 272 + (16 * kk + 8 * hh) * 2);
                S[tq] = __builtin_amdgcn_mfma_f32_32x32x16_bf16(kf[kk], bq, S[tq], 0, 0, 0); }
        }
#pragma unroll
        for (int tq = 0; tq < 4; ++tq) {
            const int t = 32 * tq + r; float ps = 0.f;
#pragma unroll
            for (int i = 0; i < 16; ++i) {
                float sv = S[tq][i];
                if (OWN) { const int key = 32 * wave + (i & 3) + 8 * (i >> 2) + 4 * hh, lim = (qi & 1) * 128 + t; if (key > lim) sv = -INFINITY; }
                const float p = __builtin_amdgcn_exp2f(sv); S[tq][i] = p; ps += p; }
            ps += sh_xor(ps, 32, lane);
            if (hh == 0) PSUM[wave * 128 + t] = ps;
#pragma unroll
            for (int g = 0; g < 4; ++g) { pg8::u32x2 w2; w2.x = pg8::cvt_pk_bf16(S[tq][4 * g], S[tq][4 * g + 1]); w2.y = pg8::cvt_pk_bf16(S[tq][4 * g + 2], S[tq][4 * g + 3]);
                *(LAS pg8::u32x2*)(L + AP_PS + t * 528 + (32 * wave + 8 * g + 4 * hh) * 2) = w2; }
        }
        if (!OWN && tid < 128) ENTn[tid] = e_n;
        LDS_WAIT(); __syncthreads();
        v4u qn[4];
        if (nxt.valid) {
#pragma unroll
            for (int j = 0; j < 4; ++j) { const int i = tid + 512 * j, rl = i >> 4, ch = i & 15; int t;
                if (OWN) t = nxt.row0 + rl; else { const int e = ENTn[rl]; t = e >= 0 ? (e >> 2) : 0; if (probe & 4) t = rl; }
                qn[j] = *(const GAS v4u*)(AQ + (size_t)t * 1024 + nxt.h * 128 + ch * 8); }
        }
        f32x16 O[2];
#pragma unroll
        for (int i = 0; i < 16; ++i) { O[0][i] = 0.f; O[1][i] = 0.f; }
#pragma unroll
        for (int kk = 0; kk < 16; ++kk) {
            const bf16x8 a0 = *(const LAS bf16x8*)(L + AP_PS + (64 * tp + r) * 528 + (16 * kk + 8 * hh) * 2), a1 = *(const LAS bf16x8*)(L + AP_PS + (64 * tp + 32 + r) * 528 + (16 * kk + 8 * hh) * 2);
            O[0] = __builtin_amdgcn_mfma_f32_32x32x16_bf16(a0, vf[kk], O[0], 0, 0, 0); O[1] = __builtin_amdgcn_mfma_f32_32x32x16_bf16(a1, vf[kk], O[1], 0, 0, 0);
        }
        const int curb = qi >> 1, nsel = curb < 3 ? curb : 3;
        if (OWN) {
            if (tid < 128) { const int t = row0 + tid; float Lo = 0.f;
#pragma unroll
                for (int w8 = 0; w8 < 8; ++w8) Lo += PSUM[w8 * 128 + tid];
                float den = Lo;
#pragma unroll
                for (int j = 0; j < 3; ++j) if (j < nsel) den += ML[((size_t)(t * 8 + h) * 3 + j) * 2 + 1];
                const float inv = 1.0f / den;
                W[tid * 4 + 0] = inv; W[tid * 4 + 1] = nsel > 0 ? inv : 0.f; W[tid * 4 + 2] = nsel > 1 ? inv : 0.f; W[tid * 4 + 3] = nsel > 2 ? inv : 0.f; }
        }
        LDS_WAIT(); __syncthreads();
        {   LAS float* OS = (LAS float*)(L + AP_PS);
#pragma unroll
            for (int q = 0; q < 2; ++q)
#pragma unroll
                for (int i = 0; i < 16; ++i) OS[(64 * tp + 32 * q + (i & 3) + 8 * (i >> 2) + 4 * hh) * 132 + 32 * dt + r] = O[q][i];
        }
        LDS_WAIT(); __syncthreads();
        {   const LAS float* OS = (const LAS float*)(L + AP_PS);
            const int rl = tid >> 2, c4 = tid & 3;
            if (!OWN) {
                const int e = (probe & 1) ? -1 : ENT[rl];
                if (e >= 0) {
                    const int te = e >> 2; bf16* dst = (te < PO_SPLIT ? PO : PO + (WS_PO2 - WS_PO) / 2 - (size_t)PO_SPLIT * 3072) + ((size_t)(te * 8 + h) * 3 + (e & 3)) * 128;
#pragma unroll
                    for (int kq = 0; kq < 4; ++kq) { const int ch = c4 + 4 * kq; const f32x4 a = *(const LAS f32x4*)(OS + rl * 132 + ch * 8), b2 = *(const LAS f32x4*)(OS + rl * 132 + ch * 8 + 4);
                        v4u w; w.x = pg8::cvt_pk_bf16(a[0], a[1]); w.y = pg8::cvt_pk_bf16(a[2], a[3]); w.z = pg8::cvt_pk_bf16(b2[0], b2[1]); w.w = pg8::cvt_pk_bf16(b2[2], b2[3]);
                        *(GAS v4u*)(dst + ch * 8) = w; }
                    if (c4 == 0) { float Ls = 0.f;
#pragma unroll
                        for (int w8 = 0; w8 < 8; ++w8) Ls += PSUM[w8 * 128 + rl];
                        float* ml = ML + ((size_t)((e >> 2) * 8 + h) * 3 + (e & 3)) * 2; ml[0] = 0.f; ml[1] = Ls; }
                }
            } else {
                const int t = row0 + rl; const f32x4 w4 = *(const LAS f32x4*)(W + rl * 4);
                const bf16* po = (t < PO_SPLIT ? PO : PO + (WS_PO2 - WS_PO) / 2 - (size_t)PO_SPLIT * 3072) + ((size_t)(t * 8 + h) * 3) * 128;
                const unsigned m0 = nsel > 0 ? 0xffffffffu : 0u, m1 = nsel > 1 ? 0xffffffffu : 0u, m2 = nsel > 2 ? 0xffffffffu : 0u;
#pragma unroll
                for (int kq = 0; kq < 4; ++kq) { const int ch = c4 + 4 * kq;
                    const f32x4 a = *(const LAS f32x4*)(OS + rl * 132 + ch * 8), b2 = *(const LAS f32x4*)(OS + rl * 132 + ch * 8 + 4);
                    v4u p0 = *(const GAS v4u*)(po + ch * 8), p1 = *(const GAS v4u*)(po + 128 + ch * 8), p2 = *(const GAS v4u*)(po + 256 + ch * 8);
                    p0 = p0 & m0; p1 = p1 & m1; p2 = p2 & m2;
                    float o8[8] = {a[0] * w4[0], a[1] * w4[0], a[2] * w4[0], a[3] * w4[0], b2[0] * w4[0], b2[1] * w4[0], b2[2] * w4[0], b2[3] * w4[0]};
#pragma unroll
                    for (int x2 = 0; x2 < 4; ++x2) {
                        o8[2 * x2] += w4[1] * __builtin_bit_cast(float, p0[x2] << 16) + w4[2] * __builtin_bit_cast(float, p1[x2] << 16) + w4[3] * __builtin_bit_cast(float, p2[x2] << 16);
                        o8[2 * x2 + 1] += w4[1] * __builtin_bit_cast(float, p0[x2] & 0xffff0000u) + w4[2] * __builtin_bit_cast(float, p1[x2] & 0xffff0000u) + w4[3] * __builtin_bit_cast(float, p2[x2] & 0xffff0000u); }
                    v4u w; w.x = pg8::cvt_pk_bf16(o8[0], o8[1]); w.y = pg8::cvt_pk_bf16(o8[2], o8[3]); w.z = pg8::cvt_pk_bf16(o8[4], o8[5]); w.w = pg8::cvt_pk_bf16(o8[6], o8[7]);
                    *(GAS v4u*)(AOUT + (size_t)(t & tmask) * 1024 + h * 128 + ch * 8) = w; }
            }
        }
        if (nxt.valid) {
#pragma unroll
            for (int j = 0; j < 4; ++j) { const int i = tid + 512 * j, rl = i >> 4, ch = i & 15; *(LAS v4u*)(Qn + rl * 272 + ch * 16) = qn[j]; }
        }
        LDS_WAIT(); __syncthreads();
        if (!nxt.valid) break;
        cur = nxt; pb ^= 1;
    }
}


struct Args { const float* in[18]; float* out; unsigned char* ws; unsigned long long ws_size; };

typedef const __attribute__((address_space(4))) Args* KArgsP;
#define KA() ({ KArgsP p_ = (KArgsP)__builtin_amdgcn_kernarg_segment_ptr(); asm volatile("" : "+s"(p_)); p_; })
#define AIN(i) ((const float*)KA()->in[i])
#define WSB ((unsigned char*)KA()->ws)
#define XIN AIN(0)
#define OUTP ((float*)KA()->out)
#define SS ((float*)(WSB + WS_SS))
#define HBP ((bf16*)(WSB + WS_HB))
#define HB ((bf16*)(WSB + WS_HB + HB_ROW0))
#define ACT ((bf16*)(WSB + WS_ACT))
constexpr int H2_BYTES = 69632, H2_QS = 0  , H2_PS = 17408  , H2_OS = 51200  ;
constexpr int H2_PSUM = 139264  , H2_ENT = 143360  , H2_PRE = 144896  , H2_WT = 146976;
#define H2_BAR() do { asm volatile("s_waitcnt lgkmcnt(0)" ::: "memory"); __builtin_amdgcn_s_barrier(); asm volatile("" ::: "memory"); } while (0)
template <bool OWN>
__device__ __forceinline__ void attn_store_rows(LAS unsigned char* L, int hf, int ht, int par, int eslot, const AItem& it, bf16* PO, float* ML, bf16* AOUT, int tmask) {
    const int rl = ht >> 2, c4 = ht & 3, h = it.h;
    const LAS float* PSUM = (const LAS float*)(L + H2_PSUM) + (par * 2 + hf) * 256; const LAS int* ENT = (const LAS int*)(L + H2_ENT) + eslot * 128;
    const LAS unsigned char* OSb = L + hf * H2_BYTES + H2_OS + rl * 272;
    const float Ls = (PSUM[rl] + PSUM[64 + rl]) + (PSUM[128 + rl] + PSUM[192 + rl]);
    if (!OWN) {
        const int e = ENT[64 * hf + rl];
        if (e >= 0) {
            const int te = e >> 2; bf16* dst = (te < PO_SPLIT ? PO : PO + (WS_PO2 - WS_PO) / 2 - (size_t)PO_SPLIT * 3072) + ((size_t)(te * 8 + h) * 3 + (e & 3)) * 128;
#pragma unroll
            for (int kq = 0; kq < 4; ++kq) { const int ch = c4 + 4 * kq; *(GAS v4u*)(dst + ch * 8) = *(const LAS v4u*)(OSb + ch * 16); }
            if (c4 == 0) { float* ml = ML + ((size_t)(te * 8 + h) * 3 + (e & 3)) * 2; ml[0] = 0.f; ml[1] = Ls; }
        }
    } else {
        const int t = it.row0 + 64 * hf + rl, curb = it.qi >> 1, nsel = curb < 3 ? curb : 3;
        float den = Ls;
#pragma unroll
        for (int j = 0; j < 3; ++j) if (j < nsel) den += ML[((size_t)(t * 8 + h) * 3 + j) * 2 + 1];
        const float inv = 1.0f / den;
        const bf16* po = (t < PO_SPLIT ? PO : PO + (WS_PO2 - WS_PO) / 2 - (size_t)PO_SPLIT * 3072) + ((size_t)(t * 8 + h) * 3) * 128;
        const unsigned m0 = nsel > 0 ? 0xffffffffu : 0u, m1 = nsel > 1 ? 0xffffffffu : 0u, m2 = nsel > 2 ? 0xffffffffu : 0u;
#pragma unroll
        for (int kq = 0; kq < 4; ++kq) { const int ch = c4 + 4 * kq;
            const v4u a = *(const LAS v4u*)(OSb + ch * 16);
            v4u p0 = *(const GAS v4u*)(po + ch * 8), p1 = *(const GAS v4u*)(po + 128 + ch * 8), p2 = *(const GAS v4u*)(po + 256 + ch * 8);
            p0 = p0 & m0; p1 = p1 & m1; p2 = p2 & m2;
            float o8[8];
#pragma unroll
            for (int x2 = 0; x2 < 4; ++x2) {
                o8[2 * x2] = (__builtin_bit_cast(float, a[x2] << 16) + __builtin_bit_cast(float, p0[x2] << 16) + __builtin_bit_cast(float, p1[x2] << 16) + __builtin_bit_cast(float, p2[x2] << 16)) * inv;
                o8[2 * x2 + 1] = (__builtin_bit_cast(float, a[x2] & 0xffff0000u) + __builtin_bit_cast(float, p0[x2] & 0xffff0000u) + __builtin_bit_cast(float, p1[x2] & 0xffff0000u) + __builtin_bit_cast(float, p2[x2] & 0xffff0000u)) * inv; }
            v4u w; w.x = pg8::cvt_pk_bf16n(o8[0], o8[1]); w.y = pg8::cvt_pk_bf16n(o8[2], o8[3]); w.z = pg8::cvt_pk_bf16n(o8[4], o8[5]); w.w = pg8::cvt_pk_bf16n(o8[6], o8[7]);
            *(GAS v4u*)(AOUT + (size_t)(t & tmask) * 1024 + h * 128 + ch * 8) = w; }
    }
}
template <bool OWN>
__device__ __forceinline__ void attn_phase2(LAS unsigned char* L, int G, const int* gcnt, const int* LIST, const bf16* AQ, const bf16* XK, const bf16* XVT, bf16* PO, float* ML, bf16* AOUT, int tmask) {
    int tid_ = threadIdx.x; asm volatile("" : "+v"(tid_)); int tid = tid_, lane = tid & 63; const int wave = __builtin_amdgcn_readfirstlane(tid >> 6);
    int r = lane & 31, hh = lane >> 5, ht = tid & 255; const int hw = wave & 3, hf = wave >> 2;
    LAS int* PRE = (LAS int*)(L + H2_PRE); LAS int* WT = (LAS int*)(L + H2_WT);
    LAS unsigned char* HB_ = L + hf * H2_BYTES;
    int total = 0;
    if (!OWN) {
        int v = (gcnt[tid] + 127) >> 7;
#pragma unroll
        for (int o = 1; o < 64; o <<= 1) { const int u = __builtin_amdgcn_ds_bpermute((lane - o) << 2, v); if (lane >= o) v += u; }
        if (lane == 63) WT[wave] = v;
        LDS_WAIT(); __syncthreads();
        int add = 0;
#pragma unroll
        for (int w8 = 0; w8 < 8; ++w8) if (w8 < wave) add += WT[w8];
        PRE[tid + 1] = v + add; if (tid == 0) PRE[0] = 0;
        LDS_WAIT(); __syncthreads();
        total = PRE[512];
    }
    AItem cur = attn_get<OWN>(0, G, PRE, total, gcnt, LIST);
    if (!cur.valid) return;
    {   LAS int* ENT = (LAS int*)(L + H2_ENT);
        if (!OWN) { if (tid < 128) ENT[tid] = (tid < cur.nrows) ? cur.list[cur.row0 + tid] : -1; LDS_WAIT(); __syncthreads(); }
#pragma unroll
        for (int j = 0; j < 4; ++j) { const int i = ht + 256 * j, rl = i >> 4, ch = i & 15; int t;
            if (OWN) t = cur.row0 + 64 * hf + rl; else { const int e = ENT[64 * hf + rl]; t = e >= 0 ? (e >> 2) : 0; }
            *(LAS v4u*)(HB_ + H2_QS + rl * 272 + ch * 16) = *(const GAS v4u*)(AQ + (size_t)t * 1024 + cur.h * 128 + ch * 8); }
        LDS_WAIT(); __syncthreads();
    }
    bf16x8 kf[2][8], vf[16]; v4u qn[4]; int e_n = -1;
#define H2_LD_K(IT) do { const bf16* kp_ = XK + (((size_t)((IT).b * 8 + (IT).h) * 8 + 2 * hw) * 8) * 512 + lane * 8; _Pragma("unroll") for (int kt = 0; kt < 2; ++kt) _Pragma("unroll") for (int kk = 0; kk < 8; ++kk) kf[kt][kk] = *(const bf16x8*)(kp_ + (size_t)(kt * 8 + kk) * 512); } while (0)
#define H2_LD_V(IT) do { const bf16* vp_ = XVT + (((size_t)((IT).b * 8 + (IT).h) * 4 + hw) * 16) * 512 + lane * 8; _Pragma("unroll") for (int kk = 0; kk < 16; ++kk) vf[kk] = *(const bf16x8*)(vp_ + (size_t)kk * 512); } while (0)
    H2_LD_K(cur);
    if (hf == 1) H2_BAR();
    AItem prv = cur; bool have_prev = false; int par = 0, es = 0;
    for (int k = 0; ; ++k) {
        { int t2_ = threadIdx.x; asm volatile("" : "+v"(t2_)); tid = t2_; lane = tid & 63; r = lane & 31; hh = lane >> 5; ht = tid & 255; }
        const AItem nxt = attn_get<OWN>(k + 1, G, PRE, total, gcnt, LIST);
        LAS float* PSUM = (LAS float*)(L + H2_PSUM) + (par * 2 + hf) * 256; LAS int* ENTn = (LAS int*)(L + H2_ENT) + (es == 2 ? 0 : es + 1) * 128;
        if (!OWN && nxt.valid && hf == 0 && tid < 128) e_n = (tid < nxt.nrows) ? nxt.list[nxt.row0 + tid] : -1;
        f32x16 S[2][2];
#pragma unroll
        for (int kt = 0; kt < 2; ++kt)
#pragma unroll
            for (int tq = 0; tq < 2; ++tq) {
#pragma unroll
                for (int i = 0; i < 16; ++i) S[kt][tq][i] = 0.f;
#pragma unroll
                for (int kk = 0; kk < 8; ++kk) { const bf16x8 bq = *(const LAS bf16x8*)(HB_ + H2_QS + (32 * tq + r) * 272 + (16 * kk + 8 * hh) * 2);
                    S[kt][tq] = __builtin_amdgcn_mfma_f32_32x32x16_bf16(kf[kt][kk], bq, S[kt][tq], 0, 0, 0); }
            }
        H2_LD_V(cur);
        H2_BAR();
        if (!OWN && nxt.valid && hf == 0 && tid < 128) ENTn[tid] = e_n;
#pragma unroll
        for (int tq = 0; tq < 2; ++tq) {
            const int t = 32 * tq + r; float ps = 0.f;
#pragma unroll
            for (int kt = 0; kt < 2; ++kt) {
#pragma unroll
                for (int i = 0; i < 16; ++i) {
                    float sv = S[kt][tq][i];
                    if (OWN) { const int key = 64 * hw + 32 * kt + (i & 3) + 8 * (i >> 2) + 4 * hh, lim = (cur.qi & 1) * 128 + 64 * hf + t; if (key > lim) sv = -INFINITY; }
                    const float p = __builtin_amdgcn_exp2f(sv); S[kt][tq][i] = p; ps += p; }
#pragma unroll
                for (int g = 0; g < 4; ++g) { pg8::u32x2 w2; w2.x = pg8::cvt_pk_bf16n(S[kt][tq][4 * g], S[kt][tq][4 * g + 1]); w2.y = pg8::cvt_pk_bf16n(S[kt][tq][4 * g + 2], S[kt][tq][4 * g + 3]);
                    *(LAS pg8::u32x2*)(HB_ + H2_PS + t * 528 + (64 * hw + 32 * kt + 8 * g + 4 * hh) * 2) = w2; }
            }
            ps += sh_xor(ps, 32, lane);
            if (hh == 0) PSUM[hw * 64 + t] = ps;
        }
        if (have_prev) attn_store_rows<OWN>(L, hf, ht, par ^ 1, es == 0 ? 2 : es - 1, prv, PO, ML, AOUT, tmask);
        H2_BAR();
        if (nxt.valid) {
#pragma unroll
            for (int j = 0; j < 4; ++j) { const int i = ht + 256 * j, rl = i >> 4, ch = i & 15; int t;
                if (OWN) t = nxt.row0 + 64 * hf + rl; else { const int e = ENTn[64 * hf + rl]; t = e >= 0 ? (e >> 2) : 0; }
                qn[j] = *(const GAS v4u*)(AQ + (size_t)t * 1024 + nxt.h * 128 + ch * 8); }
        }
        f32x16 O[2];
#pragma unroll
        for (int i = 0; i < 16; ++i) { O[0][i] = 0.f; O[1][i] = 0.f; }
#pragma unroll
        for (int kk = 0; kk < 16; ++kk) {
            const bf16x8 a0 = *(const LAS bf16x8*)(HB_ + H2_PS + r * 528 + (16 * kk + 8 * hh) * 2), a1 = *(const LAS bf16x8*)(HB_ + H2_PS + (32 + r) * 528 + (16 * kk + 8 * hh) * 2);
            O[0] = __builtin_amdgcn_mfma_f32_32x32x16_bf16(a0, vf[kk], O[0], 0, 0, 0); O[1] = __builtin_amdgcn_mfma_f32_32x32x16_bf16(a1, vf[kk], O[1], 0, 0, 0);
        }
        H2_BAR();
#pragma unroll
        for (int tq = 0; tq < 2; ++tq)
#pragma unroll
            for (int i = 0; i < 16; ++i) *(LAS unsigned short*)(HB_ + H2_OS + (32 * tq + (i & 3) + 8 * (i >> 2) + 4 * hh) * 272 + (32 * hw + r) * 2) = (unsigned short)f2bf(O[tq][i]);
        if (nxt.valid) {
#pragma unroll
            for (int j = 0; j < 4; ++j) { const int i = ht + 256 * j, rl = i >> 4, ch = i & 15; *(LAS v4u*)(HB_ + H2_QS + rl * 272 + ch * 16) = qn[j]; }
            H2_LD_K(nxt);
        }
        H2_BAR();
        prv = cur; have_prev = true; par ^= 1; es = (es == 2) ? 0 : es + 1;
        if (!nxt.valid) break;
        cur = nxt;
    }
    if (hf == 0) H2_BAR();
    { int t2_ = threadIdx.x; asm volatile("" : "+v"(t2_)); ht = t2_ & 255; }
    attn_store_rows<OWN>(L, hf, ht, par ^ 1, es == 0 ? 2 : es - 1, prv, PO, ML, AOUT, tmask);
    LDS_WAIT(); __syncthreads();
#undef H2_LD_K
#undef H2_LD_V
}

enum { WK_IN = 0, WK_OUT, WK_KV, WK_Q, WK_O, WK_UP, WK_DN };
constexpr int I_IN = 16 * 96, I_SQ = 16 * 32, I_KV = 16 * 64, I_UP = 16 * 176, I_DN = 44 * 32;
#define AIN2(i) AIN(i)
#define WSB2 WSB
__device__ __forceinline__ void weight_item(int kind, int l, int r, LAS float* scr, int lane) {
    if (kind == WK_IN) { const int kb = r / 96, nb = r % 96, c0 = nb * 32;
        const float* W = AIN2(2) + (size_t)l * D * MIN_; const float* g = AIN2(1) + l * D;
        bf16* WR = (bf16*)(WSB2 + WS_WINR) + (size_t)l * 1536 * D; bf16* WTt = (bf16*)(WSB2 + WS_WINT) + (size_t)l * 1536 * D;
        if (c0 < 512) transpose_item(W, MIN_, kb * 64, c0, g, WR, D, c0, nullptr, 0, scr, lane);
        else if (c0 < 1024) transpose_item(W, MIN_, kb * 64, c0, g, WTt, D, c0 - 512, nullptr, 0, scr, lane);
        else if (c0 < 2048) transpose_item(W, MIN_, kb * 64, c0, g, WTt, D, 512 + c0 - 1024, nullptr, 0, scr, lane);
        else transpose_item(W, MIN_, kb * 64, c0, g, WR, D, 512 + c0 - 2048, nullptr, 0, scr, lane);
    } else if (kind == WK_OUT) { const int kb = r / 32, nb = r % 32;
        transpose_item(AIN2(5) + (size_t)l * D * D, D, kb * 64, nb * 32, nullptr, (bf16*)(WSB2 + WS_WOUT) + (size_t)l * D * D, D, nb * 32, nullptr, 0, scr, lane);
    } else if (kind == WK_KV) { const int kb = r / 64, nb = r % 64, c0 = nb * 32;
        if (c0 < 1024) transpose_item(AIN2(7), 2048, kb * 64, c0, AIN2(6), (bf16*)(WSB2 + WS_WK), D, c0, nullptr, 0, scr, lane);
        else transpose_item(AIN2(7), 2048, kb * 64, c0, AIN2(6), (bf16*)(WSB2 + WS_WV), D, c0 - 1024, nullptr, 0, scr, lane);
    } else if (kind == WK_Q) { const int kb = r / 32, nb = r % 32;
        transpose_item(AIN2(10) + (size_t)l * D * D, D, kb * 64, nb * 32, AIN2(9) + l * D, (bf16*)(WSB2 + WS_WQ) + (size_t)l * D * D, D, nb * 32, nullptr, 0, scr, lane);
    } else if (kind == WK_O) { const int kb = r / 32, nb = r % 32;
        transpose_item(AIN2(12) + (size_t)l * D * D, D, kb * 64, nb * 32, nullptr, (bf16*)(WSB2 + WS_WO) + (size_t)l * D * D, D, nb * 32, nullptr, 0, scr, lane);
    } else if (kind == WK_UP) { const int kb = r / 176, nb = r % 176, c0 = nb * 32;
        const int bj = c0 >= FF, cp = c0 - bj * FF, d0 = (cp / 128) * 256 + bj * 128 + (cp % 128);
        transpose_item(AIN2(14) + (size_t)l * D * FF2, FF2, kb * 64, c0, AIN2(13) + l * D, (bf16*)(WSB2 + WS_WUP) + (size_t)l * FF2 * D, D, d0, nullptr, 0, scr, lane);
    } else { const int kb = r / 32, nb = r % 32;
        transpose_item(AIN2(17) + (size_t)l * FF * D, D, kb * 64, nb * 32, nullptr, (bf16*)(WSB2 + WS_WDN) + (size_t)l * D * FF, FF, nb * 32, nullptr, 0, scr, lane); }
}
__device__ __forceinline__ void weight_set(int set, int widx, int nw, LAS float* scr, int lane) {
    if (set == 0) {
        for (int it = widx; it < I_IN; it += nw) weight_item(WK_IN, 0, it, scr, lane);
    } else if (set == 1) {
        constexpr int N = (I_SQ + I_UP + I_DN) + (I_IN + I_SQ + I_UP + I_DN);
        for (int it = widx; it < N; it += nw) { int r = it;
            if (r < I_SQ) { weight_item(WK_OUT, 0, r, scr, lane); continue; } r -= I_SQ;
            if (r < I_UP) { weight_item(WK_UP, 0, r, scr, lane); continue; } r -= I_UP;
            if (r < I_DN) { weight_item(WK_DN, 0, r, scr, lane); continue; } r -= I_DN;
            if (r < I_IN) { weight_item(WK_IN, 1, r, scr, lane); continue; } r -= I_IN;
            if (r < I_SQ) { weight_item(WK_OUT, 1, r, scr, lane); continue; } r -= I_SQ;
            if (r < I_UP) { weight_item(WK_UP, 1, r, scr, lane); continue; } r -= I_UP;
            weight_item(WK_DN, 1, r, scr, lane); }
    } else {
        constexpr int N = I_KV + 4 * I_SQ + 2 * I_UP + 2 * I_DN;
        for (int it = widx; it < N; it += nw) { int r = it;
            if (r < I_KV) { weight_item(WK_KV, 0, r, scr, lane); continue; } r -= I_KV;
            if (r < 2 * I_SQ) { weight_item(WK_Q, r / I_SQ, r % I_SQ, scr, lane); continue; } r -= 2 * I_SQ;
            if (r < 2 * I_SQ) { weight_item(WK_O, r / I_SQ, r % I_SQ, scr, lane); continue; } r -= 2 * I_SQ;
            if (r < 2 * I_UP) { weight_item(WK_UP, 2 + r / I_UP, r % I_UP, scr, lane); continue; } r -= 2 * I_UP;
            weight_item(WK_DN, 2 + r / I_DN, r % I_DN, scr, lane); }
    }
}

__global__ void __launch_bounds__(NWAVES * 64, 2) yoco_fwd(Args args) {
    extern __shared__ __attribute__((aligned(16))) unsigned char lds[];
    LAS unsigned char* L = (LAS unsigned char*)lds;
    volatile LAS unsigned* MISC = (volatile LAS unsigned*)(L + MISC_OFF);
    const int tid = threadIdx.x, lane = tid & 63, wave = __builtin_amdgcn_readfirstlane(tid >> 6);
    const int G = gridDim.x;
    for (int u = tid; u < (LDS_BYTES - RING_BYTES) / 4; u += NWAVES * 64) ((LAS unsigned*)(L + RING_BYTES))[u] = 0u;
    __syncthreads();
    (void)xcd_barrier_post((unsigned*)(WSB + WS_CTL) + CW_BAR, MISC + 8);
#define GRID_BAR() do { XcdBarrier b_; b_.bar = (unsigned*)(WSB + WS_CTL) + CW_BAR; b_.x = xb_xcc_id(); b_.st = (volatile LAS unsigned*)(L + MISC_OFF) + 8; xcd_barrier(b_); } while (0)

    for (int rp_ = 0; rp_ < REPS(1); ++rp_) {
        LAS float* scr = (LAS float*)(L + wave * 16384);
        const int gw = blockIdx.x * NWAVES + wave, NGW = G * NWAVES;
        weight_set(0, gw, NGW, scr, lane);
        { const int gt = blockIdx.x * (NWAVES * 64) + tid, NTH = G * NWAVES * 64;
          for (int i = gt; i < 2 * D * 8; i += NTH) { const int l = i / (D * 8), k = (i / 8) % D, j = i & 7;
              ((float*)(WSB + WS_WG))[i] = AIN(2)[(size_t)l * D * MIN_ + (size_t)k * MIN_ + 3072 + j] * AIN(1)[l * D + k]; } }
        { const int gt = blockIdx.x * (NWAVES * 64) + tid, NTH = G * NWAVES * 64; bf16* ON = (bf16*)(WSB + WS_ONES);
          for (int i = gt; i < 128; i += NTH) ON[128 * 1024 + i] = (bf16)0; }
        { const int gt = blockIdx.x * (NWAVES * 64) + tid, NTH = G * NWAVES * 64; float* RP = (float*)(WSB + WS_ROPE);
          for (int i = gt; i < T * 16; i += NTH) { const int pos = i >> 4, k = i & 15; const double inv = pow(500000.0, -(double)(2 * k) / 32.0), ang = (double)pos * inv;
              RP[i] = (float)cos(ang); RP[T * 16 + i] = (float)sin(ang); } }
        for (int m = gw; m < T; m += NGW) {
            const GAS f32x4* xr = (const GAS f32x4*)(XIN + (size_t)m * D) + lane; f32x4 v[4]; float s = 0.f;
#pragma unroll
            for (int j = 0; j < 4; ++j) { v[j] = xr[64 * j]; s += (v[j].x * v[j].x + v[j].y * v[j].y) + (v[j].z * v[j].z + v[j].w * v[j].w); }
            s = wave_sum(s, lane);
            GAS unsigned long long* o8 = (GAS unsigned long long*)(HB + (size_t)m * D) + lane;
#pragma unroll
            for (int j = 0; j < 4; ++j) o8[64 * j] = (unsigned long long)pk2(v[j].x, v[j].y) | ((unsigned long long)pk2(v[j].z, v[j].w) << 32);
            if (lane == 0) *(f32x4*)(SS + (size_t)m * 4) = (f32x4){s, 0.f, 0.f, 0.f};
        }
        { const int gt = blockIdx.x * (NWAVES * 64) + tid, NTH = G * NWAVES * 64;
          for (int i = gt; i < 2 * 1024 / 8; i += NTH) ((GAS v4u*)HBP)[i] = (v4u){0u, 0u, 0u, 0u};
          for (int i = gt; i < 128 * 1024 / 8; i += NTH) ((GAS v4u*)(HB + (size_t)T * D))[i] = (v4u){0u, 0u, 0u, 0u}; }
    GRID_BAR();
    }
    if (DUP == 8) { for (int rp_ = 0; rp_ < 8; ++rp_) GRID_BAR(); }

#define GRIDN() ({ int g_ = gridDim.x; asm volatile("" : "+s"(g_)); g_; })
#define BLK() ({ int b_ = blockIdx.x; asm volatile("" : "+s"(b_)); b_; })
    LAS unsigned char* ring = L; LAS unsigned char* el = L + EPI_OFF;
#pragma unroll
    for (int l = 0; l < 4; ++l) {
#if MIXERS
        if (l < 2) {
            bf16* MQ = (bf16*)(WSB + WS_MQ); bf16* MK = (bf16*)(WSB + WS_MK); bf16* OGB = (bf16*)(WSB + WS_OG); bf16* KVT = (bf16*)(WSB + WS_KVT);
            bf16* CT = (bf16*)(WSB + WS_CT); bf16* HG = (bf16*)(WSB + WS_HG);
            float* BCUM = (float*)(WSB + WS_BCUM); float* IG = (float*)(WSB + WS_IG); float* WGT = (float*)(WSB + WS_WGT); float* DECAY = (float*)(WSB + WS_DECAY); bf16* NCT = (bf16*)(WSB + WS_NCT); bf16* WROW = (bf16*)(WSB + WS_ONES); const bf16* ZROW = (const bf16*)(WSB + WS_ONES + 256 * 1024);
            const float* ssm = SS + (size_t)((2 * l) & 3) * T * 4;
            for (int rp_ = 0; rp_ < REPS(2); ++rp_) {
            for (int c = BLK(); c < 256; c += GRIDN())
                mlstm_gates_item(L, c, HB, (const float*)(WSB + WS_WG) + (size_t)l * D * 8, ssm, AIN(3) + l * 8, BCUM, IG, WGT, DECAY, WROW);
            GRID_BAR();
            {
                pg8::Gemm g{HB, (const bf16*)(WSB + WS_WINR) + (size_t)l * 1536 * D, T, 1536, D, 256};
                pg8::StaticOrder S; S.init(T, 1536, GRIDN(), BLK());
                pg8::EpiIn E{MQ, MK, OGB, ssm};
                pg8::gemm_phase<pg8::EpiIn, pg8::StaticOrder, true, true>(ring, el, g, S, E);
            }
            {
                pg8::Gemm g{(const bf16*)(WSB + WS_WINT) + (size_t)l * 1536 * D, HB, 1536, T, D, 256};
                pg8::StaticOrder S; S.init(1536, T, GRIDN(), BLK());
                pg8::EpiInT E{KVT, ssm, 1536, 64, WGT};
                pg8::gemm_phase<pg8::EpiInT, pg8::StaticOrder, true, true>(ring, el, g, S, E);
            }
            GRID_BAR();
            }
            for (int rp_ = 0; rp_ < REPS(3); ++rp_) {
            { int t4 = threadIdx.x; asm volatile("" : "+v"(t4)); const int wv4 = __builtin_amdgcn_readfirstlane(t4 >> 6);
              if (wv4 >= 3 && rp_ == 0) weight_set(l + 1, BLK() * 5 + (wv4 - 3), GRIDN() * 5, (LAS float*)(L + (wv4 - 3) * 16384), t4 & 63); }
            mlstm_scan(KVT, DECAY, CT, NCT, WROW, ZROW, GRIDN());
            GRID_BAR();
            }
            if (DUP == 13) { mlstm_scan(KVT, DECAY, HG, HG, WROW, ZROW, GRIDN(), true); GRID_BAR(); }
            for (int rp_ = 0; rp_ < REPS(4); ++rp_) {
            mlstm_out_phase(L, GRIDN(), MQ, MK, KVT, CT, NCT, BCUM, WGT, OGB, AIN(4) + l * D, HG);
            GRID_BAR();
            }
            for (int rp_ = 0; rp_ < REPS(10); ++rp_) {
                const bool dummy = (DUP == 10) && rp_ == 0;
                pg8::Gemm g{HG, (const bf16*)(WSB + WS_WOUT) + (size_t)l * D * D, T, D, D, 256};
                pg8::StaticOrder S; S.init(T, D, GRIDN(), BLK());
                pg8::EpiRes E{HB, SS + (size_t)((2 * l + 1) & 3) * T * 4, nullptr}; (void)dummy;
                pg8::gemm_phase<pg8::EpiRes, pg8::StaticOrder, true, true>(ring, el, g, S, E);
                if (dummy) GRID_BAR();
            }
            if (0) {
                pg8::Gemm g{HG, (const bf16*)(WSB + WS_WOUT) + (size_t)l * D * D, T, D, D, 256};
                pg8::StaticOrder S; S.init(T, D, GRIDN(), BLK());
                pg8::EpiRes E{HB, SS + (size_t)((2 * l + 1) & 3) * T * 4, nullptr};
                pg8::gemm_phase<pg8::EpiRes, pg8::StaticOrder, true, true>(ring, el, g, S, E);
            }
            GRID_BAR();
        }
#if MIXERS >= 2
        else {
            const int j = l - 2;
            bf16* XK = (bf16*)(WSB + WS_XK); bf16* XVT = (bf16*)(WSB + WS_XVT); bf16* AQ = (bf16*)(WSB + WS_AQ); bf16* PO = (bf16*)(WSB + WS_PO);
            float* KMEAN = (float*)(WSB + WS_KMEAN); float* ML = (float*)(WSB + WS_ML); int* LIST = (int*)(WSB + WS_LIST); int* gcnt = (int*)(WSB + WS_GCNT) + j * 512;
            const float* ssm = SS + (size_t)((2 * l) & 3) * T * 4; const float* RP = (const float*)(WSB + WS_ROPE);
            for (int rp_ = 0; rp_ < REPS(5); ++rp_) {
            if (l == 2) {
                { pg8::Gemm g{HB, (const bf16*)(WSB + WS_WK), T, D, D, 256}; pg8::StaticOrder S; S.init(T, D, GRIDN(), BLK());
                  pg8::EpiQK E{XK, ssm, AIN(8), RP, KMEAN, 1.0f, 1};
                  pg8::gemm_phase<pg8::EpiQK, pg8::StaticOrder, true, true>(ring, el, g, S, E); }
                { pg8::Gemm g{(const bf16*)(WSB + WS_WV), HB, D, T, D, 256}; pg8::StaticOrder S; S.init(D, T, GRIDN(), BLK());
                  pg8::EpiInT E{XVT, ssm, 1024, 0, nullptr};
                  pg8::gemm_phase<pg8::EpiInT, pg8::StaticOrder, true, true>(ring, el, g, S, E); }
            }
            { pg8::Gemm g{HB, (const bf16*)(WSB + WS_WQ) + (size_t)j * D * D, T, D, D, 256}; pg8::StaticOrder S; S.init(T, D, GRIDN(), BLK());
              pg8::EpiQK E{AQ, ssm, AIN(11) + j * 128, RP, nullptr, 0.08838834764831845f * 1.4426950408889634f, 0};
              pg8::gemm_phase<pg8::EpiQK, pg8::StaticOrder, true, true>(ring, el, g, S, E); }
            GRID_BAR();
            }
            for (int rp_ = 0; rp_ < REPS(11); ++rp_) {
            const bool dummy = (DUP == 11) && rp_ == 0;
            moba_gate_phase(L, GRIDN(), AQ, KMEAN, dummy ? gcnt + 2048 : gcnt, dummy ? (int*)(WSB + WS_WINR) : LIST);
            GRID_BAR();
            }
            for (int rp_ = 0; rp_ < REPS(6); ++rp_) {
            attn_phase2<false>(L, GRIDN(), gcnt, LIST, AQ, XK, XVT, PO, ML, nullptr, 0);
            GRID_BAR();
            }
            for (int rp_ = 0; rp_ < REPS(12); ++rp_) {
            const bool dummy = (DUP == 12) && rp_ == 0;
            attn_phase2<true>(L, GRIDN(), gcnt, LIST, AQ, XK, XVT, PO, ML, dummy ? HB : AQ, dummy ? 8191 : 0x7fffffff);
            GRID_BAR();
            }
            { int t2 = threadIdx.x; asm volatile("" : "+v"(t2)); const int gt = BLK() * (NWAVES * 64) + t2, NTH = GRIDN() * NWAVES * 64;
              unsigned zu = 0u; asm volatile("" : "+v"(zu));
              for (int i = gt; i < 128 * 1024 / 8; i += NTH) ((GAS v4u*)(HB + (size_t)T * D))[i] = (v4u){zu, zu, zu, zu}; }
            { pg8::Gemm g{AQ, (const bf16*)(WSB + WS_WO) + (size_t)j * D * D, T, D, D, 256}; pg8::StaticOrder S; S.init(T, D, GRIDN(), BLK());
              pg8::EpiRes E{HB, SS + (size_t)((2 * l + 1) & 3) * T * 4, nullptr};
              pg8::gemm_phase<pg8::EpiRes, pg8::StaticOrder, true, true>(ring, el, g, S, E); }
            GRID_BAR();
        }
#endif
#endif
        const bool mix_on = (MIXERS >= 2) || (MIXERS == 1 && l < 2);
        const int ssf = mix_on ? 2 * l + 1 : 2 * l;
#ifndef SKIP_UP
        for (int rp_ = 0; rp_ < REPS(7); ++rp_) {
            pg8::Gemm g{HBP, (const bf16*)(WSB + WS_WUP) + (size_t)l * FF2 * D, 65 * 256, FF2, D, 254};
            pg8::StaticOrder S; S.init(65 * 256, FF2, GRIDN(), BLK());
            pg8::EpiConv E{ACT, SS + (size_t)(ssf & 3) * T * 4, AIN(15) + (size_t)l * 3 * FF2, AIN(16) + (size_t)l * FF2};
            pg8::gemm_phase<pg8::EpiConv, pg8::StaticOrder, true, true>(ring, el, g, S, E);
            GRID_BAR();
        }
#endif
#ifndef SKIP_DN
        for (int rp_ = 0; rp_ < REPS(9); ++rp_) {
            const bool dummy = (DUP == 9) && rp_ == 0;
            pg8::Gemm g{ACT, (const bf16*)(WSB + WS_WDN) + (size_t)l * D * FF, T, D, FF, 256};
            pg8::StaticOrder S; S.init(T, D, GRIDN(), BLK());
            pg8::EpiRes E{HB, (l < 3) ? SS + (size_t)((2 * l + 2) & 3) * T * 4 : nullptr, (l == 3) ? OUTP : nullptr}; (void)dummy;
            pg8::gemm_phase<pg8::EpiRes, pg8::StaticOrder, true, true>(ring, el, g, S, E);
            GRID_BAR();
        }
#endif
    }
    { int t3 = threadIdx.x; asm volatile("" : "+v"(t3)); if (BLK() == 0 && t3 == 0) if (xb_ld((unsigned*)(WSB + WS_CTL) + CW_BAR + XB_TMO)) OUTP[0] = 1.0e6f; }
}

#undef WSB
#undef XIN
#undef OUTP
#undef SS
#undef HBP
#undef HB
#undef ACT
extern "C" void kernel_launch(void* const* d_in, const int* in_sizes, int n_in, void* d_out, int out_size, void* d_ws, size_t ws_size, hipStream_t stream) {
    static int grid = 0;
    if (grid == 0) {
        int dev = 0, cus = 0;
        if (n_in != 18 || out_size != T * D || ws_size < WS_END) { fprintf(stderr, "kernel_launch: unexpected problem geometry (n_in %d out %d ws %zu)\n", n_in, out_size, ws_size); grid = -1; return; }
        if (hipGetDevice(&dev) != hipSuccess || hipDeviceGetAttribute(&cus, hipDeviceAttributeMultiprocessorCount, dev) != hipSuccess) { grid = -1; return; }
        if (hipFuncSetAttribute((const void*)yoco_fwd, hipFuncAttributeMaxDynamicSharedMemorySize, LDS_BYTES) != hipSuccess) { fprintf(stderr, "hipFuncSetAttribute failed\n"); grid = -1; return; }
        (void)hipGetLastError();
        grid = cus;
    }
    if (grid < 0) return;
    (void)hipMemsetAsync((char*)d_ws + WS_CTL, 0, CTL_ZERO_BYTES, stream);
    Args a{};
    for (int i = 0; i < 18; ++i) a.in[i] = (const float*)d_in[i];
    a.out = (float*)d_out; a.ws = (unsigned char*)d_ws; a.ws_size = (unsigned long long)ws_size;
    hipLaunchKernelGGL(yoco_fwd, dim3(grid), dim3(NWAVES * 64), LDS_BYTES, stream, a);
}
```

Baseline: 2.461 ms.

## Precompute per-unit rstd into LDS and deepen attention item prefetch pipeline

GEMM epilogues no longer compute RMS rstd from global sum-of-squares per row. Instead, at the start of each gemm phase the block precomputes rstd for its first eight units into a shared LDS table, and the epilogues index that table. The attention phase changes from a strided item lookup to a contiguous per-block walk with binary search, prefetches entries and Q two items ahead, and makes stores branchless by redirecting inactive writes to a dump buffer. The aim is to cut global loads and branches in epilogues and to hide attention load latency, at the cost of LDS space, unconditional dummy stores, and an assumption that each block handles at most eight units.

```diff
diff --git a/kernel.hip b/kernel.hip
--- a/kernel.hip
+++ b/kernel.hip
@@ -54,9 +54,9 @@
 constexpr float NEPS = 1e-6f;
 
 struct EpiRes {
-    static constexpr bool PERM = true;
+    static constexpr bool PERM = true; static constexpr int RSMODE = 0;
     bf16_t* hb; float* ss; float* fout;
-    __device__ __forceinline__ void operator()(f32x4 (&acc)[2][2][4][2], const Unit& u, int wr, int wc, int fr_, int fq_, PG8_LAS unsigned char* el, int wid, int lane_) const {
+    __device__ __forceinline__ void operator()(f32x4 (&acc)[2][2][4][2], const Unit& u, int wr, int wc, int fr_, int fq_, PG8_LAS unsigned char* el, int wid, int lane_, const PG8_LAS float* rsu) const {
         int ln_ = lane_; asm volatile("" : "+v"(ln_)); const int lane = ln_, fr = ln_ & 15, fq = ln_ >> 4; (void)fr_; (void)fq_;
         u32x4 pre[2][4][2];
 #pragma unroll
@@ -93,11 +93,11 @@
 };
 
 struct EpiConv {
-    static constexpr bool PERM = true;
+    static constexpr bool PERM = true; static constexpr int RSMODE = 1; static constexpr int tmax = 16384; __device__ __forceinline__ int tok0(const Unit& u) const { return u.pm * 254 - 2; }
     bf16_t* act; const float* ss; const float* cw; const float* cb;
     static __device__ __forceinline__ float ror1(float v) { return __builtin_bit_cast(float, __builtin_amdgcn_update_dpp(0, __builtin_bit_cast(int, v), 0x121, 0xf, 0xf, false)); }
     static __device__ __forceinline__ float ror2(float v) { return __builtin_bit_cast(float, __builtin_amdgcn_update_dpp(0, __builtin_bit_cast(int, v), 0x122, 0xf, 0xf, false)); }
-    __device__ __forceinline__ void operator()(f32x4 (&acc)[2][2][4][2], const Unit& u, int wr, int wc, int fr_, int fq_, PG8_LAS unsigned char* el, int wid, int lane_) const {
+    __device__ __forceinline__ void operator()(f32x4 (&acc)[2][2][4][2], const Unit& u, int wr, int wc, int fr_, int fq_, PG8_LAS unsigned char* el, int wid, int lane_, const PG8_LAS float* rsu) const {
         int ln_ = lane_; asm volatile("" : "+v"(ln_)); const int lane = ln_, fr = ln_ & 15, fq = ln_ >> 4; (void)lane; (void)fr_; (void)fq_;
         const int t0 = u.pm * 254 - 2;
         const int cl = wc * 32 + 8 * fq;
@@ -105,7 +105,7 @@
 #pragma unroll
         for (int ai = 0; ai < 2; ++ai)
 #pragma unroll
-            for (int m = 0; m < 4; ++m) { const int t = t0 + ai * HALF + wr * 64 + m * 16 + fr; rs[ai][m] = (t >= 0 && t < TT) ? rstd4(ss, t) : 0.f; }
+            for (int m = 0; m < 4; ++m) rs[ai][m] = rsu[ai * HALF + wr * 64 + m * 16 + fr];
 #pragma unroll
         for (int n = 0; n < 2; ++n)
 #pragma unroll
@@ -174,9 +174,9 @@
 
 
 struct EpiIn {
-    static constexpr bool PERM = true;
+    static constexpr bool PERM = true; static constexpr int RSMODE = 1; static constexpr int tmax = 16384; __device__ __forceinline__ int tok0(const Unit& u) const { return u.pm * 256; }
     bf16_t* q; bf16_t* k; bf16_t* og; const float* ss;
-    __device__ __forceinline__ void operator()(f32x4 (&acc)[2][2][4][2], const Unit& u, int wr, int wc, int fr_, int fq_, PG8_LAS unsigned char* el, int wid, int lane_) const {
+    __device__ __forceinline__ void operator()(f32x4 (&acc)[2][2][4][2], const Unit& u, int wr, int wc, int fr_, int fq_, PG8_LAS unsigned char* el, int wid, int lane_, const PG8_LAS float* rsu) const {
         int ln_ = lane_; asm volatile("" : "+v"(ln_)); const int lane = ln_, fr = ln_ & 15, fq = ln_ >> 4; (void)lane; (void)fr_; (void)fq_;
         bf16_t* dst; int ldc, c0; float sc;
         if (u.pn < 2) { dst = q; ldc = 512; c0 = 256 * u.pn; sc = 0.08838834764831845f; }
@@ -186,7 +186,7 @@
 #pragma unroll
             for (int m = 0; m < 4; ++m) {
                 const int row = u.pm * BM + ai * HALF + wr * 64 + m * 16 + fr;
-                const float rs = rstd4(ss, row) * sc;
+                const float rs = rsu[ai * HALF + wr * 64 + m * 16 + fr] * sc;
 #pragma unroll
                 for (int bj = 0; bj < 2; ++bj) {
                     const f32x4 v0 = acc[ai][bj][m][0] * rs, v1 = acc[ai][bj][m][1] * rs;
@@ -197,16 +197,14 @@
     }
 };
 struct EpiInT {
-    static constexpr bool PERM = true;
+    static constexpr bool PERM = true; static constexpr int RSMODE = 2; static constexpr int tmax = 16384; __device__ __forceinline__ int tok0(const Unit& u) const { return u.pn * 256; }
     bf16_t* o; const float* ss; int nrows, ch; const float* wgt;
-    __device__ __forceinline__ void operator()(f32x4 (&acc)[2][2][4][2], const Unit& u, int wr, int wc, int fr_, int fq_, PG8_LAS unsigned char* el, int wid, int lane_) const {
+    __device__ __forceinline__ void operator()(f32x4 (&acc)[2][2][4][2], const Unit& u, int wr, int wc, int fr_, int fq_, PG8_LAS unsigned char* el, int wid, int lane_, const PG8_LAS float* rsu) const {
         int ln_ = lane_; asm volatile("" : "+v"(ln_)); const int lane = ln_, fr = ln_ & 15, fq = ln_ >> 4; (void)lane; (void)fr_; (void)fq_;
 #pragma unroll
         for (int bj = 0; bj < 2; ++bj) {
             const int t = u.pn * BM + bj * HALF + wc * 32 + 8 * fq;
-            f32x4 r0, r1;
-#pragma unroll
-            for (int i = 0; i < 4; ++i) { r0[i] = rstd4(ss, t + i); r1[i] = rstd4(ss, t + 4 + i); }
+            f32x4 r0 = *(const PG8_LAS f32x4*)(rsu + bj * HALF + wc * 32 + 8 * fq), r1 = *(const PG8_LAS f32x4*)(rsu + bj * HALF + wc * 32 + 8 * fq + 4);
             if (wgt && u.pm >= 2) { const float* wp = wgt + (size_t)(u.pm - 2) * TT + t; r0 = r0 * *(const f32x4*)wp; r1 = r1 * *(const f32x4*)(wp + 4); }
 #pragma unroll
             for (int ai = 0; ai < 2; ++ai)
@@ -227,9 +225,9 @@
 
 
 struct EpiQK {
-    static constexpr bool PERM = false;
+    static constexpr bool PERM = false; static constexpr int RSMODE = 1; static constexpr int tmax = 16384; __device__ __forceinline__ int tok0(const Unit& u) const { return u.pm * 256; }
     bf16_t* o; const float* ss; const float* gain; const float* rope; float* kmean; float oscale; int kfrag;
-    __device__ __forceinline__ void operator()(f32x4 (&acc)[2][2][4][2], const Unit& u, int wr, int wc, int fr_, int fq_, PG8_LAS unsigned char* el, int wid, int lane_) const {
+    __device__ __forceinline__ void operator()(f32x4 (&acc)[2][2][4][2], const Unit& u, int wr, int wc, int fr_, int fq_, PG8_LAS unsigned char* el, int wid, int lane_, const PG8_LAS float* rsu) const {
         int ln_ = lane_; asm volatile("" : "+v"(ln_)); const int lane = ln_, fr = ln_ & 15, fq = ln_ >> 4; (void)lane; (void)fr_; (void)fq_;
         PG8_LAS float* P = (PG8_LAS float*)el;
         PG8_LAS float* KS = (PG8_LAS float*)(el + 8192);
@@ -238,7 +236,7 @@
 #pragma unroll
             for (int m = 0; m < 4; ++m) {
                 const int rl = ai * HALF + wr * 64 + m * 16 + fr;
-                const float rs = rstd4(ss, u.pm * BM + rl);
+                const float rs = rsu[rl];
 #pragma unroll
                 for (int bj = 0; bj < 2; ++bj) {
                     const f32x4 x0 = acc[ai][bj][m][0] * rs, x1 = acc[ai][bj][m][1] * rs;
@@ -320,6 +318,12 @@
 #define PG8_SCHED __builtin_amdgcn_sched_barrier(0)
     Unit cur, nxt; int ui = 0;
     if (!S.next(0, cur)) return;
+    const PG8_LAS float* RSL = (const PG8_LAS float*)(elds + 22528);
+    if constexpr (Epi::RSMODE != 0) {
+        PG8_LAS float* RS = (PG8_LAS float*)(elds + 22528); Unit uu;
+#pragma unroll 1
+        for (int j = 0; j < 4; ++j) { const int i = 2 * j + (tid >> 8); if (S.next(i, uu)) { const int t = E.tok0(uu) + (tid & 255); RS[i * 256 + (tid & 255)] = (t >= 0 && t < E.tmax) ? rstd4(E.ss, t) : 0.f; } }
+    }
     f32x4 acc[2][2][4][2];
 #pragma unroll
     for (int a = 0; a < 2; ++a)
@@ -383,7 +387,7 @@
             }
         }
         if constexpr (ALIGN_EPI) { if (wr == 0) PG8_BAR; }
-        { E(acc, cur, wr, wc, fr, fq, elds, wid, lane); S.done(cur); }
+        { E(acc, cur, wr, wc, fr, fq, elds, wid, lane, RSL + (ui & 7) * 256); S.done(cur); }
         if (!has_next) break;
 #pragma unroll
         for (int a = 0; a < 2; ++a)
@@ -450,6 +454,7 @@
 constexpr size_t WS_XK = 223 * MiB;
 constexpr size_t WS_XVT = 255 * MiB;
 constexpr size_t WS_KMEAN = 287 * MiB;
+constexpr size_t WS_DUMP = 287 * MiB + 512 * 1024;
 constexpr size_t WS_AQ = 288 * MiB;
 constexpr size_t WS_LIST = 320 * MiB;
 constexpr size_t WS_ML = 337 * MiB;
@@ -1008,30 +1013,31 @@
 #define HB ((bf16*)(WSB + WS_HB + HB_ROW0))
 #define ACT ((bf16*)(WSB + WS_ACT))
 constexpr int H2_BYTES = 69632, H2_QS = 0  , H2_PS = 17408  , H2_OS = 51200  ;
-constexpr int H2_PSUM = 139264  , H2_ENT = 143360  , H2_PRE = 144896  , H2_WT = 146976;
+constexpr int H2_PSUM = 139264  , H2_ENT = 143360  , H2_PRE = 144896  , H2_WT = 146976, H2_GL = 147072  ;
 #define H2_BAR() do { asm volatile("s_waitcnt lgkmcnt(0)" ::: "memory"); __builtin_amdgcn_s_barrier(); asm volatile("" ::: "memory"); } while (0)
 template <bool OWN>
-__device__ __forceinline__ void attn_store_rows(LAS unsigned char* L, int hf, int ht, int par, int eslot, const AItem& it, bf16* PO, float* ML, bf16* AOUT, int tmask) {
+__device__ __forceinline__ void attn_store_rows(LAS unsigned char* L, int hf, int ht, int par, int eslot, const AItem& it, bf16* PO, float* ML, bf16* AOUT, int tmask, bool live, unsigned char* dump) {
     const int rl = ht >> 2, c4 = ht & 3, h = it.h;
     const LAS float* PSUM = (const LAS float*)(L + H2_PSUM) + (par * 2 + hf) * 256; const LAS int* ENT = (const LAS int*)(L + H2_ENT) + eslot * 128;
     const LAS unsigned char* OSb = L + hf * H2_BYTES + H2_OS + rl * 272;
     const float Ls = (PSUM[rl] + PSUM[64 + rl]) + (PSUM[128 + rl] + PSUM[192 + rl]);
     if (!OWN) {
-        const int e = ENT[64 * hf + rl];
-        if (e >= 0) {
-            const int te = e >> 2; bf16* dst = (te < PO_SPLIT ? PO : PO + (WS_PO2 - WS_PO) / 2 - (size_t)PO_SPLIT * 3072) + ((size_t)(te * 8 + h) * 3 + (e & 3)) * 128;
-#pragma unroll
-            for (int kq = 0; kq < 4; ++kq) { const int ch = c4 + 4 * kq; *(GAS v4u*)(dst + ch * 8) = *(const LAS v4u*)(OSb + ch * 16); }
-            if (c4 == 0) { float* ml = ML + ((size_t)(te * 8 + h) * 3 + (e & 3)) * 2; ml[0] = 0.f; ml[1] = Ls; }
-        }
+        const int e = ENT[64 * hf + rl]; const bool ok = live && e >= 0; const int es_ = e >= 0 ? e : 0;
+        const int te = es_ >> 2; bf16* dst = (te < PO_SPLIT ? PO : PO + (WS_PO2 - WS_PO) / 2 - (size_t)PO_SPLIT * 3072) + ((size_t)(te * 8 + h) * 3 + (es_ & 3)) * 128;
+        if (!ok) dst = (bf16*)dump;
+#pragma unroll
+        for (int kq = 0; kq < 4; ++kq) { const int ch = c4 + 4 * kq; *(GAS v4u*)(dst + ch * 8) = *(const LAS v4u*)(OSb + ch * 16); }
+        float* ml = ML + ((size_t)(te * 8 + h) * 3 + (es_ & 3)) * 2; if (!ok || c4 != 0) ml = (float*)(dump + 512);
+        ml[0] = 0.f; ml[1] = Ls;
     } else {
         const int t = it.row0 + 64 * hf + rl, curb = it.qi >> 1, nsel = curb < 3 ? curb : 3;
         float den = Ls;
 #pragma unroll
-        for (int j = 0; j < 3; ++j) if (j < nsel) den += ML[((size_t)(t * 8 + h) * 3 + j) * 2 + 1];
+        for (int j = 0; j < 3; ++j) { const float lj = ML[((size_t)(t * 8 + h) * 3 + j) * 2 + 1]; den += (j < nsel) ? lj : 0.f; }
         const float inv = 1.0f / den;
         const bf16* po = (t < PO_SPLIT ? PO : PO + (WS_PO2 - WS_PO) / 2 - (size_t)PO_SPLIT * 3072) + ((size_t)(t * 8 + h) * 3) * 128;
         const unsigned m0 = nsel > 0 ? 0xffffffffu : 0u, m1 = nsel > 1 ? 0xffffffffu : 0u, m2 = nsel > 2 ? 0xffffffffu : 0u;
+        bf16* orow = live ? AOUT + (size_t)(t & tmask) * 1024 + h * 128 : (bf16*)dump;
 #pragma unroll
         for (int kq = 0; kq < 4; ++kq) { const int ch = c4 + 4 * kq;
             const v4u a = *(const LAS v4u*)(OSb + ch * 16);
@@ -1043,18 +1049,34 @@
                 o8[2 * x2] = (__builtin_bit_cast(float, a[x2] << 16) + __builtin_bit_cast(float, p0[x2] << 16) + __builtin_bit_cast(float, p1[x2] << 16) + __builtin_bit_cast(float, p2[x2] << 16)) * inv;
                 o8[2 * x2 + 1] = (__builtin_bit_cast(float, a[x2] & 0xffff0000u) + __builtin_bit_cast(float, p0[x2] & 0xffff0000u) + __builtin_bit_cast(float, p1[x2] & 0xffff0000u) + __builtin_bit_cast(float, p2[x2] & 0xffff0000u)) * inv; }
             v4u w; w.x = pg8::cvt_pk_bf16n(o8[0], o8[1]); w.y = pg8::cvt_pk_bf16n(o8[2], o8[3]); w.z = pg8::cvt_pk_bf16n(o8[4], o8[5]); w.w = pg8::cvt_pk_bf16n(o8[6], o8[7]);
-            *(GAS v4u*)(AOUT + (size_t)(t & tmask) * 1024 + h * 128 + ch * 8) = w; }
-    }
-}
+            *(GAS v4u*)(orow + ch * 8) = w; }
+    }
+}
+struct AWalk { int idx, end, hb; };
 template <bool OWN>
-__device__ __forceinline__ void attn_phase2(LAS unsigned char* L, int G, const int* gcnt, const int* LIST, const bf16* AQ, const bf16* XK, const bf16* XVT, bf16* PO, float* ML, bf16* AOUT, int tmask) {
+__device__ __forceinline__ AItem attn_at(const AWalk& w, const LAS int* PRE, const LAS int* GL, const int* LIST) {
+    AItem it; it.valid = w.idx < w.end;
+    if (OWN) { const int ix = it.valid ? w.idx : 0; it.qi = ix >> 3; it.h = ix & 7; it.b = it.qi >> 1; it.row0 = 128 * it.qi; it.nrows = 128; it.list = nullptr; }
+    else { const int hb = w.hb; it.qi = 0; it.h = hb >> 6; it.b = hb & 63; const int i = it.valid ? w.idx - PRE[hb] : 0, n = it.valid ? GL[hb] : 0;
+        it.row0 = 128 * i; it.nrows = (n - 128 * i) < 128 ? (n - 128 * i) : 128; it.list = LIST + list_off(it.h, it.b); }
+    return it;
+}
+template <bool OWN>
+__device__ __forceinline__ void attn_step(AWalk& w, int G, const LAS int* PRE) {
+    if (OWN) { w.idx += G; return; }
+    w.idx += 1;
+    if (w.idx < w.end) { while (PRE[w.hb + 1] <= w.idx) ++w.hb; }
+}
+template <bool OWN>
+__device__ __forceinline__ void attn_phase2(LAS unsigned char* L, int G, const int* gcnt, const int* LIST, const bf16* AQ, const bf16* XK, const bf16* XVT, bf16* PO, float* ML, bf16* AOUT, int tmask, unsigned char* dump) {
     int tid_ = threadIdx.x; asm volatile("" : "+v"(tid_)); int tid = tid_, lane = tid & 63; const int wave = __builtin_amdgcn_readfirstlane(tid >> 6);
     int r = lane & 31, hh = lane >> 5, ht = tid & 255; const int hw = wave & 3, hf = wave >> 2;
-    LAS int* PRE = (LAS int*)(L + H2_PRE); LAS int* WT = (LAS int*)(L + H2_WT);
+    LAS int* PRE = (LAS int*)(L + H2_PRE); LAS int* WT = (LAS int*)(L + H2_WT); LAS int* GL = (LAS int*)(L + H2_GL);
     LAS unsigned char* HB_ = L + hf * H2_BYTES;
-    int total = 0;
+    AWalk w;
     if (!OWN) {
-        int v = (gcnt[tid] + 127) >> 7;
+        const int gc = gcnt[tid]; GL[tid] = gc;
+        int v = (gc + 127) >> 7;
 #pragma unroll
         for (int o = 1; o < 64; o <<= 1) { const int u = __builtin_amdgcn_ds_bpermute((lane - o) << 2, v); if (lane >= o) v += u; }
         if (lane == 63) WT[wave] = v;
@@ -1064,12 +1086,17 @@
         for (int w8 = 0; w8 < 8; ++w8) if (w8 < wave) add += WT[w8];
         PRE[tid + 1] = v + add; if (tid == 0) PRE[0] = 0;
         LDS_WAIT(); __syncthreads();
-        total = PRE[512];
-    }
-    AItem cur = attn_get<OWN>(0, G, PRE, total, gcnt, LIST);
+        const unsigned total = (unsigned)PRE[512];
+        w.idx = (int)(((unsigned)blockIdx.x * total) / (unsigned)G); w.end = (int)((((unsigned)blockIdx.x + 1u) * total) / (unsigned)G);
+        int lo = 0, hi = 512;
+        if (w.idx < w.end) { while (hi - lo > 1) { const int mid = (lo + hi) >> 1; if (PRE[mid] <= w.idx) lo = mid; else hi = mid; } }
+        w.hb = lo;
+    } else { w.idx = (int)blockIdx.x; w.end = 1024; w.hb = 0; }
+    AItem cur = attn_at<OWN>(w, PRE, GL, LIST);
     if (!cur.valid) return;
+    attn_step<OWN>(w, G, PRE); AItem nxt = attn_at<OWN>(w, PRE, GL, LIST);
     {   LAS int* ENT = (LAS int*)(L + H2_ENT);
-        if (!OWN) { if (tid < 128) ENT[tid] = (tid < cur.nrows) ? cur.list[cur.row0 + tid] : -1; LDS_WAIT(); __syncthreads(); }
+        if (!OWN) { if (tid < 128) { ENT[tid] = (tid < cur.nrows) ? cur.list[cur.row0 + tid] : -1; ENT[128 + tid] = (nxt.valid && tid < nxt.nrows) ? nxt.list[nxt.row0 + tid] : -1; } LDS_WAIT(); __syncthreads(); }
 #pragma unroll
         for (int j = 0; j < 4; ++j) { const int i = ht + 256 * j, rl = i >> 4, ch = i & 15; int t;
             if (OWN) t = cur.row0 + 64 * hf + rl; else { const int e = ENT[64 * hf + rl]; t = e >= 0 ? (e >> 2) : 0; }
@@ -1084,9 +1111,17 @@
     AItem prv = cur; bool have_prev = false; int par = 0, es = 0;
     for (int k = 0; ; ++k) {
         { int t2_ = threadIdx.x; asm volatile("" : "+v"(t2_)); tid = t2_; lane = tid & 63; r = lane & 31; hh = lane >> 5; ht = tid & 255; }
-        const AItem nxt = attn_get<OWN>(k + 1, G, PRE, total, gcnt, LIST);
-        LAS float* PSUM = (LAS float*)(L + H2_PSUM) + (par * 2 + hf) * 256; LAS int* ENTn = (LAS int*)(L + H2_ENT) + (es == 2 ? 0 : es + 1) * 128;
-        if (!OWN && nxt.valid && hf == 0 && tid < 128) e_n = (tid < nxt.nrows) ? nxt.list[nxt.row0 + tid] : -1;
+        attn_step<OWN>(w, G, PRE); const AItem nx2 = attn_at<OWN>(w, PRE, GL, LIST);
+        const int es1 = es == 2 ? 0 : es + 1, es2 = es1 == 2 ? 0 : es1 + 1;
+        LAS float* PSUM = (LAS float*)(L + H2_PSUM) + (par * 2 + hf) * 256;
+        if (!OWN) { const int tl = tid & 127; const bool in = tl < nx2.nrows; const int ev = nx2.list[in ? nx2.row0 + tl : 0]; e_n = in ? ev : -1; }
+        {
+            const LAS int* ENT1 = (const LAS int*)(L + H2_ENT) + es1 * 128;
+#pragma unroll
+            for (int j = 0; j < 4; ++j) { const int i = ht + 256 * j, rl = i >> 4, ch = i & 15; int t;
+                if (OWN) t = nxt.row0 + 64 * hf + rl; else { const int e = ENT1[64 * hf + rl]; t = e >= 0 ? (e >> 2) : 0; }
+                qn[j] = *(const GAS v4u*)(AQ + (size_t)t * 1024 + nxt.h * 128 + ch * 8); }
+        }
         f32x16 S[2][2];
 #pragma unroll
         for (int kt = 0; kt < 2; ++kt)
@@ -1100,7 +1135,6 @@
             }
         H2_LD_V(cur);
         H2_BAR();
-        if (!OWN && nxt.valid && hf == 0 && tid < 128) ENTn[tid] = e_n;
 #pragma unroll
         for (int tq = 0; tq < 2; ++tq) {
             const int t = 32 * tq + r; float ps = 0.f;
@@ -1118,14 +1152,9 @@
             ps += sh_xor(ps, 32, lane);
             if (hh == 0) PSUM[hw * 64 + t] = ps;
         }
-        if (have_prev) attn_store_rows<OWN>(L, hf, ht, par ^ 1, es == 0 ? 2 : es - 1, prv, PO, ML, AOUT, tmask);
+        attn_store_rows<OWN>(L, hf, ht, par ^ 1, have_prev ? (es == 0 ? 2 : es - 1) : es, prv, PO, ML, AOUT, tmask, have_prev, dump);
         H2_BAR();
-        if (nxt.valid) {
-#pragma unroll
-            for (int j = 0; j < 4; ++j) { const int i = ht + 256 * j, rl = i >> 4, ch = i & 15; int t;
-                if (OWN) t = nxt.row0 + 64 * hf + rl; else { const int e = ENTn[64 * hf + rl]; t = e >= 0 ? (e >> 2) : 0; }
-                qn[j] = *(const GAS v4u*)(AQ + (size_t)t * 1024 + nxt.h * 128 + ch * 8); }
-        }
+        H2_LD_K(nxt);
         f32x16 O[2];
 #pragma unroll
         for (int i = 0; i < 16; ++i) { O[0][i] = 0.f; O[1][i] = 0.f; }
@@ -1139,19 +1168,17 @@
         for (int tq = 0; tq < 2; ++tq)
 #pragma unroll
             for (int i = 0; i < 16; ++i) *(LAS unsigned short*)(HB_ + H2_OS + (32 * tq + (i & 3) + 8 * (i >> 2) + 4 * hh) * 272 + (32 * hw + r) * 2) = (unsigned short)f2bf(O[tq][i]);
-        if (nxt.valid) {
-#pragma unroll
-            for (int j = 0; j < 4; ++j) { const int i = ht + 256 * j, rl = i >> 4, ch = i & 15; *(LAS v4u*)(HB_ + H2_QS + rl * 272 + ch * 16) = qn[j]; }
-            H2_LD_K(nxt);
-        }
+#pragma unroll
+        for (int j = 0; j < 4; ++j) { const int i = ht + 256 * j, rl = i >> 4, ch = i & 15; *(LAS v4u*)(HB_ + H2_QS + rl * 272 + ch * 16) = qn[j]; }
+        if (!OWN && nx2.valid && hf == 0 && tid < 128) ((LAS int*)(L + H2_ENT))[es2 * 128 + tid] = e_n;
         H2_BAR();
-        prv = cur; have_prev = true; par ^= 1; es = (es == 2) ? 0 : es + 1;
+        prv = cur; have_prev = true; par ^= 1; es = es1;
         if (!nxt.valid) break;
-        cur = nxt;
+        cur = nxt; nxt = nx2;
     }
     if (hf == 0) H2_BAR();
     { int t2_ = threadIdx.x; asm volatile("" : "+v"(t2_)); ht = t2_ & 255; }
-    attn_store_rows<OWN>(L, hf, ht, par ^ 1, es == 0 ? 2 : es - 1, prv, PO, ML, AOUT, tmask);
+    attn_store_rows<OWN>(L, hf, ht, par ^ 1, es == 0 ? 2 : es - 1, prv, PO, ML, AOUT, tmask, true, dump);
     LDS_WAIT(); __syncthreads();
 #undef H2_LD_K
 #undef H2_LD_V
@@ -1330,12 +1357,12 @@
             GRID_BAR();
             }
             for (int rp_ = 0; rp_ < REPS(6); ++rp_) {
-            attn_phase2<false>(L, GRIDN(), gcnt, LIST, AQ, XK, XVT, PO, ML, nullptr, 0);
+            attn_phase2<false>(L, GRIDN(), gcnt, LIST, AQ, XK, XVT, PO, ML, nullptr, 0, WSB + WS_DUMP);
             GRID_BAR();
             }
             for (int rp_ = 0; rp_ < REPS(12); ++rp_) {
             const bool dummy = (DUP == 12) && rp_ == 0;
-            attn_phase2<true>(L, GRIDN(), gcnt, LIST, AQ, XK, XVT, PO, ML, dummy ? HB : AQ, dummy ? 8191 : 0x7fffffff);
+            attn_phase2<true>(L, GRIDN(), gcnt, LIST, AQ, XK, XVT, PO, ML, dummy ? HB : AQ, dummy ? 8191 : 0x7fffffff, WSB + WS_DUMP);
             GRID_BAR();
             }
             { int t2 = threadIdx.x; asm volatile("" : "+v"(t2)); const int gt = BLK() * (NWAVES * 64) + t2, NTH = GRIDN() * NWAVES * 64;
```

Result: no change. 2.424 ms (-1.5%).
